# Performance work log

Measured on AMD Instinct MI355X. Metric: run time of the kernel, lower is better.

The kernel has to match this reference:

```python
"""Interleaved hybrid decoder trunk: 2 layers, layer i uses token mixer (i mod 2).

Layer 0: mLSTM matrix memory (xLSTM, chunkwise-parallel, stabilised exponential gating).
Layer 1: LongNet-style dilated causal sliding-window attention with three (window, dilation)
         head groups merged by their softmax denominators (NoPE).
Every layer: macaron pair of half-step SwiGLU FFNs around the token mixer; each sub-layer is
adaLN-modulated by the conditioning vector c (shift / scale / gate) and post-normalised with
DeepNorm residual scaling  x <- LayerNorm(alpha * x + sublayer(x)).

Inputs : x (BATCH, SEQ, D_MODEL) float32, c (BATCH, D_MODEL) float32, parameters.
Output : (BATCH, SEQ, D_MODEL).
"""
import jax, jax.numpy as jnp
from jax import lax

D_MODEL = 1024
BATCH = 16
SEQ = 4096
DEPTH = 2

N_MIXERS = 2
N_SUB = 3
D_FF = 2816
MLSTM_HEADS = 8
MLSTM_DQK = D_MODEL // (2 * MLSTM_HEADS)
MLSTM_DV = D_MODEL // MLSTM_HEADS
MLSTM_CHUNK = 64
CONV_WIDTH = 4
MLSTM_QK_COLS = 2 * MLSTM_HEADS * MLSTM_DQK
MLSTM_V_COLS = MLSTM_HEADS * MLSTM_DV
DIL_GROUPS = ((128, 1), (512, 4), (2048, 16))
N_GROUPS = len(DIL_GROUPS)
ATTN_HEADS = 8
ATTN_HEAD_DIM = D_MODEL // ATTN_HEADS
ATTN_PROJ = N_GROUPS * 3 * ATTN_HEADS * ATTN_HEAD_DIM
ALPHA = (2 * DEPTH) ** 0.25
BETA = (8 * DEPTH) ** -0.25
LN_EPS = 1e-5
RMS_EPS = 1e-6
N_MLSTM_LAYERS = (DEPTH + 1) // 2
N_ATTN_LAYERS = DEPTH // 2


def _layer_norm(x, g, b):
    xf = x.astype(jnp.float32)
    mu = xf.mean(-1, keepdims=True)
    var = jnp.square(xf - mu).mean(-1, keepdims=True)
    return ((xf - mu) * lax.rsqrt(var + LN_EPS) * g.astype(jnp.float32) + b.astype(jnp.float32)).astype(x.dtype)


def _swiglu(h, w_in, w_out):
    g, u = jnp.split(h @ w_in, 2, axis=-1)
    return (jax.nn.silu(g) * u) @ w_out


def _causal_dwconv(x, w):
    k_w, ch = w.shape
    xp = jnp.pad(x, ((0, 0), (k_w - 1, 0), (0, 0)))
    return lax.conv_general_dilated(xp, w[:, None, :].astype(x.dtype), window_strides=(1,), padding='VALID',
                                    dimension_numbers=('NWC', 'WIO', 'NWC'), feature_group_count=ch)


def _mlstm_cell_chunkwise(q, k, v, i_pre, log_f):
    B, S, H, DK = q.shape
    DV = v.shape[-1]
    L = MLSTM_CHUNK
    nc = S // L

    def chunks(t):
        return jnp.moveaxis(t.reshape((B, nc, L, H) + t.shape[3:]), 3, 1)

    qc = chunks(q.astype(jnp.float32)) * (DK ** -0.5)
    kc = chunks(k.astype(jnp.float32))
    vc = chunks(v.astype(jnp.float32))
    ig = chunks(i_pre)
    bcum = jnp.cumsum(chunks(log_f), axis=-1)
    b_last = bcum[..., -1]

    a = b_last[..., None] - bcum + ig
    m_loc = a.max(-1)
    wa = jnp.exp(a - m_loc[..., None])
    c_loc = jnp.einsum('bhcl,bhclv,bhclk->bhcvk', wa, vc, kc)
    n_loc = jnp.einsum('bhcl,bhclk->bhck', wa, kc)

    def step(carry, inp):
        c_st, n_st, m_st = carry
        cl, nl, ml, bl = inp
        m_new = jnp.maximum(bl + m_st, ml)
        sp = jnp.exp(bl + m_st - m_new)
        sl = jnp.exp(ml - m_new)
        c_new = sp[..., None, None] * c_st + sl[..., None, None] * cl
        n_new = sp[..., None] * n_st + sl[..., None] * nl
        return (c_new, n_new, m_new), (c_st, n_st, m_st)

    init = (jnp.zeros((B, H, DV, DK), jnp.float32), jnp.zeros((B, H, DK), jnp.float32),
            jnp.zeros((B, H), jnp.float32))
    xs = (jnp.moveaxis(c_loc, 2, 0), jnp.moveaxis(n_loc, 2, 0), jnp.moveaxis(m_loc, 2, 0), jnp.moveaxis(b_last, 2, 0))
    _, (c_prev, n_prev, m_prev) = lax.scan(step, init, xs)
    c_prev = jnp.moveaxis(c_prev, 0, 2)
    n_prev = jnp.moveaxis(n_prev, 0, 2)
    m_prev = jnp.moveaxis(m_prev, 0, 2)

    causal = jnp.tril(jnp.ones((L, L), dtype=bool))
    dlog = jnp.where(causal, bcum[..., :, None] - bcum[..., None, :] + ig[..., None, :], -jnp.inf)
    inter_log = bcum + m_prev[..., None]
    m = jnp.maximum(inter_log, dlog.max(-1))
    sc = jnp.einsum('bhcik,bhcjk->bhcij', qc, kc) * jnp.exp(dlog - m[..., None])
    inter_w = jnp.exp(inter_log - m)
    num = jnp.einsum('bhcij,bhcjv->bhciv', sc, vc) + inter_w[..., None] * jnp.einsum('bhcik,bhcvk->bhciv', qc, c_prev)
    den = sc.sum(-1) + inter_w * jnp.einsum('bhcik,bhck->bhci', qc, n_prev)
    h = num / jnp.maximum(jnp.abs(den), jnp.exp(-m))[..., None]
    return jnp.moveaxis(h, 1, 3).reshape(B, S, H, DV)


def _mlstm_mixer(h, w_in, gate_bias, conv_w, head_gain, w_out):
    B, S, _ = h.shape
    proj = h @ w_in
    qk = proj[..., :MLSTM_QK_COLS]
    v = proj[..., MLSTM_QK_COLS:MLSTM_QK_COLS + MLSTM_V_COLS]
    o = proj[..., MLSTM_QK_COLS + MLSTM_V_COLS:MLSTM_QK_COLS + 2 * MLSTM_V_COLS]
    gates = proj[..., MLSTM_QK_COLS + 2 * MLSTM_V_COLS:].astype(jnp.float32) + gate_bias.astype(jnp.float32)
    qk = jax.nn.silu(_causal_dwconv(qk, conv_w))
    q = qk[..., :MLSTM_QK_COLS // 2].reshape(B, S, MLSTM_HEADS, MLSTM_DQK)
    k = qk[..., MLSTM_QK_COLS // 2:].reshape(B, S, MLSTM_HEADS, MLSTM_DQK)
    v = v.reshape(B, S, MLSTM_HEADS, MLSTM_DV)
    i_pre = gates[..., :MLSTM_HEADS]
    log_f = jax.nn.log_sigmoid(gates[..., MLSTM_HEADS:])
    ht = _mlstm_cell_chunkwise(q, k, v, i_pre, log_f)
    ht = ht * lax.rsqrt(jnp.mean(jnp.square(ht), axis=-1, keepdims=True) + RMS_EPS)
    ht = ht.reshape(B, S, MLSTM_V_COLS) * head_gain.astype(jnp.float32)
    y = jax.nn.sigmoid(o.astype(jnp.float32)) * ht
    return y.astype(h.dtype) @ w_out


def _dilated_window_attention(q, k, v, window, dilation):
    B, S, H, Dh = q.shape
    blk = window // dilation
    unit = blk * dilation
    s_pad = -(-S // unit) * unit
    nb = s_pad // unit

    def to_blocks(t):
        t = jnp.pad(t.astype(jnp.float32), ((0, 0), (0, s_pad - S), (0, 0), (0, 0)))
        t = jnp.swapaxes(t.reshape(B, s_pad // dilation, dilation, H, Dh), 1, 2)
        return t.reshape(B, dilation, nb, blk, H, Dh)

    def with_prev(t):
        prev = jnp.pad(t, ((0, 0), (0, 0), (1, 0), (0, 0), (0, 0), (0, 0)))[:, :, :-1]
        return jnp.concatenate([prev, t], axis=3)

    qb = to_blocks(q)
    kc = with_prev(to_blocks(k))
    vc = with_prev(to_blocks(v))
    s = jnp.einsum('brnqhd,brnkhd->brnhqk', qb, kc) * (Dh ** -0.5)
    qi = jnp.arange(blk)[:, None]
    ki = jnp.arange(2 * blk)[None, :]
    band = (ki >= qi) & (ki <= qi + blk)
    has_prev = (jnp.arange(nb) > 0)[:, None, None] | (ki >= blk)[None]
    mask = band[None] & has_prev
    s = jnp.where(mask[:, None], s, -jnp.inf)
    mx = s.max(-1, keepdims=True)
    e = jnp.exp(s - mx)
    den = e.sum(-1)
    o = jnp.einsum('brnhqk,brnkhd->brnqhd', e, vc) / jnp.swapaxes(den, 3, 4)[..., None]
    lse = jnp.swapaxes(mx[..., 0] + jnp.log(den), 3, 4)

    def from_blocks(t):
        t = t.reshape((B, dilation, s_pad // dilation) + t.shape[4:])
        t = jnp.swapaxes(t, 1, 2).reshape((B, s_pad) + t.shape[3:])
        return t[:, :S]

    return from_blocks(o), from_blocks(lse)


def _dilated_mixer(h, w_in, w_out):
    B, S, _ = h.shape
    proj = (h @ w_in).reshape(B, S, N_GROUPS, 3, ATTN_HEADS, ATTN_HEAD_DIM)
    outs, lses = [], []
    for g, (window, dilation) in enumerate(DIL_GROUPS):
        o_g, lse_g = _dilated_window_attention(proj[:, :, g, 0], proj[:, :, g, 1], proj[:, :, g, 2], window, dilation)
        outs.append(o_g)
        lses.append(lse_g)
    wts = jax.nn.softmax(jnp.stack(lses, 0), axis=0)
    o = jnp.sum(wts[..., None] * jnp.stack(outs, 0), axis=0)
    return o.reshape(B, S, ATTN_HEADS * ATTN_HEAD_DIM).astype(h.dtype) @ w_out


def _dense(key, fan_in, shape, scale=1.0):
    return jax.random.normal(key, shape, jnp.float32) * (scale * fan_in ** -0.5)


def setup_inputs(seed: int = 0) -> dict:
    key = jax.random.key(seed)
    ks = jax.random.split(key, 20)
    na, nb_ = N_MLSTM_LAYERS, N_ATTN_LAYERS
    x = jax.random.normal(ks[0], (BATCH, SEQ, D_MODEL), jnp.float32)
    c = jax.random.normal(ks[1], (BATCH, D_MODEL), jnp.float32)
    ada_w = _dense(ks[2], D_MODEL, (DEPTH, D_MODEL, N_SUB * 3 * D_MODEL), 0.1)
    ada_b = 0.01 * jax.random.normal(ks[3], (DEPTH, N_SUB * 3 * D_MODEL), jnp.float32)
    ln_g = 1.0 + 0.02 * jax.random.normal(ks[4], (DEPTH, N_SUB, D_MODEL), jnp.float32)
    ln_b = 0.02 * jax.random.normal(ks[5], (DEPTH, N_SUB, D_MODEL), jnp.float32)
    ffn_w_in = _dense(ks[6], D_MODEL, (DEPTH, 2, D_MODEL, 2 * D_FF))
    ffn_w_out = _dense(ks[7], D_FF, (DEPTH, 2, D_FF, D_MODEL), BETA)
    mlstm_w_in = jnp.concatenate([
        _dense(ks[8], D_MODEL, (na, D_MODEL, MLSTM_QK_COLS)),
        _dense(ks[9], D_MODEL, (na, D_MODEL, MLSTM_V_COLS), BETA),
        _dense(ks[10], D_MODEL, (na, D_MODEL, MLSTM_V_COLS + 2 * MLSTM_HEADS)),
    ], axis=-1)
    mlstm_gate_bias = jnp.concatenate([
        0.1 * jax.random.normal(ks[11], (na, MLSTM_HEADS), jnp.float32),
        3.0 + 3.0 * jax.random.uniform(ks[12], (na, MLSTM_HEADS), jnp.float32),
    ], axis=-1)
    mlstm_conv_w = _dense(ks[13], CONV_WIDTH, (na, CONV_WIDTH, MLSTM_QK_COLS))
    mlstm_head_gain = 1.0 + 0.02 * jax.random.normal(ks[14], (na, MLSTM_V_COLS), jnp.float32)
    mlstm_w_out = _dense(ks[15], MLSTM_V_COLS, (na, MLSTM_V_COLS, D_MODEL), BETA)
    qkv_scale = jnp.array([1.0, 1.0, BETA], jnp.float32)[:, None]
    attn_w_in = (_dense(ks[16], D_MODEL, (nb_, D_MODEL, N_GROUPS, 3, ATTN_HEADS * ATTN_HEAD_DIM)) * qkv_scale
                 ).reshape(nb_, D_MODEL, ATTN_PROJ)
    attn_w_out = _dense(ks[17], ATTN_HEADS * ATTN_HEAD_DIM, (nb_, ATTN_HEADS * ATTN_HEAD_DIM, D_MODEL), BETA)
    return {'x': x, 'c': c, 'ada_w': ada_w, 'ada_b': ada_b, 'ln_g': ln_g, 'ln_b': ln_b,
            'ffn_w_in': ffn_w_in, 'ffn_w_out': ffn_w_out, 'mlstm_w_in': mlstm_w_in,
            'mlstm_gate_bias': mlstm_gate_bias, 'mlstm_conv_w': mlstm_conv_w,
            'mlstm_head_gain': mlstm_head_gain, 'mlstm_w_out': mlstm_w_out,
            'attn_w_in': attn_w_in, 'attn_w_out': attn_w_out}


def reference(x, c, ada_w, ada_b, ln_g, ln_b, ffn_w_in, ffn_w_out, mlstm_w_in, mlstm_gate_bias,
              mlstm_conv_w, mlstm_head_gain, mlstm_w_out, attn_w_in, attn_w_out):
    B = x.shape[0]
    cond = jax.nn.silu(c)
    for layer in range(DEPTH):
        mod = (cond @ ada_w[layer] + ada_b[layer]).reshape(B, N_SUB, 3, 1, D_MODEL)

        def modulate(h, s):
            return h * (1.0 + mod[:, s, 1]) + mod[:, s, 0]

        def post(h, out, s, weight):
            return _layer_norm(ALPHA * h + weight * (1.0 + mod[:, s, 2]) * out, ln_g[layer, s], ln_b[layer, s])

        x = post(x, _swiglu(modulate(x, 0), ffn_w_in[layer, 0], ffn_w_out[layer, 0]), 0, 0.5)
        j = layer // N_MIXERS
        if layer % N_MIXERS == 0:
            y = _mlstm_mixer(modulate(x, 1), mlstm_w_in[j], mlstm_gate_bias[j], mlstm_conv_w[j],
                             mlstm_head_gain[j], mlstm_w_out[j])
        else:
            y = _dilated_mixer(modulate(x, 1), attn_w_in[j], attn_w_out[j])
        x = post(x, y, 1, 1.0)
        x = post(x, _swiglu(modulate(x, 2), ffn_w_in[layer, 1], ffn_w_out[layer, 1]), 2, 0.5)
    return x
```

## Files before the change

kernel.hip:

```cpp
#include <hip/hip_runtime.h>
#include <hip/hip_cooperative_groups.h>
#include <cstdio>
#include <cstdint>
namespace cg = cooperative_groups;
namespace pg8 {
#define PG8_LAS __attribute__((address_space(3)))
typedef unsigned short bf16_t;
typedef short bf16x8 __attribute__((ext_vector_type(8)));
typedef float f32x4 __attribute__((ext_vector_type(4)));
typedef unsigned u32x4 __attribute__((ext_vector_type(4)));
constexpr int BM = 256, BK = 64, HALF = 128, HTB = HALF * BK * 2  , STAGE_BYTES = 8 * HTB, NXCD = 8, WGM = 8;

__host__ __device__ __forceinline__ int lds_byte(int r, int c) { const int st = (r >> 4) * 2 + (c >> 5), rr = r & 15, cc = c & 31, ob = rr * 64 + cc * 2; return st * 1024 + (ob ^ (((ob >> 9) & 1) << 5)); }
__host__ __device__ __forceinline__ void stage_rc(int b, int& R, int& C) { const int st = b / 1024, sb = b % 1024, swz = sb ^ (((sb >> 9) & 1) << 5); R = (st >> 1) * 16 + swz / 64; C = (st & 1) * 32 + (swz % 64) / 2; }
__host__ __device__ __forceinline__ int perm32(int rho) { const int n = rho >> 4, i = rho & 15; return 8 * (i >> 2) + 4 * n + (i & 3); }

struct Unit { int pm, pn; };
struct Gemm { const bf16_t* A; const bf16_t* Bt; int M, N, K; };

struct StaticOrder {
    int nM, nN, nwg, G, c;
    __host__ __device__ void init(int M, int N, int G_, int c_) { nM = M / BM; nN = N / BM; nwg = nM * nN; G = G_; c = c_; }
    __host__ __device__ bool next(int i, Unit& u) const {
        const long L = (long)i * G + c; if (L >= nwg) return false;
        int wgid = (int)L; { const int q = nwg / NXCD, r = nwg % NXCD, xcd = wgid % NXCD, off = wgid / NXCD; wgid = (xcd < r ? xcd * (q + 1) : r * (q + 1) + (xcd - r) * q) + off; }
        const int nig = WGM * nN, gid = wgid / nig, fm = gid * WGM, gsz = (nM - fm) < WGM ? (nM - fm) : WGM;
        u.pm = fm + ((wgid % nig) % gsz); u.pn = (wgid % nig) / gsz; return true;
    }
    __device__ __forceinline__ void a_ready(const Unit&) const {}
    __device__ __forceinline__ void done(const Unit&) const {}
};

__device__ __forceinline__ unsigned cvt_pk_bf16(float lo, float hi) { unsigned r; asm volatile("v_cvt_pk_bf16_f32 %0, %1, %2" : "=v"(r) : "v"(lo), "v"(hi)); return r; }
typedef float f32x2 __attribute__((ext_vector_type(2)));
template <class Epi, class Sched, bool ALIGN_EPI = false, bool SP2 = false>
__device__ __forceinline__ void gemm_phase(PG8_LAS unsigned char* lds, const Gemm g, const Sched& S, const Epi& E) {
    int tid_l = threadIdx.x; asm volatile("" : "+v"(tid_l)); const int tid = tid_l, wid = __builtin_amdgcn_readfirstlane(tid >> 6), lane = tid & 63, wr = wid >> 2, wc = wid & 3, fr = lane & 15, fq = lane >> 4;
    const int K = g.K, nt = K / BK;
    unsigned voffA[2], voffB[2];
#pragma unroll
    for (int i = 0; i < 2; ++i) { int R, C; stage_rc(tid * 16 + i * 8192, R, C); const int Rb = Epi::PERM ? ((R & ~31) + perm32(R & 31)) : R;
        voffA[i] = (unsigned)(R * K + C) * 2u; voffB[i] = (unsigned)(Rb * K + C) * 2u; }
    const size_t kstep = (size_t)(BK * 2);
    const size_t hstep = (size_t)HALF * K * 2;
    const size_t tstep = 2 * hstep;
    const unsigned ldsw = (unsigned)wid * 1024u;
    const int aoff = lds_byte(wr * 64 + fr, fq * 8), boff = lds_byte(wc * 32 + fr, fq * 8);
#define PG8_SA(b, h) (((b) * 2 + (h)) * HTB)
#define PG8_SB(b, h) ((4 + (b) * 2 + (h)) * HTB)
#define PG8_STAGE(bufoff, gbase, voff) do { _Pragma("unroll") for (int _i = 0; _i < 2; ++_i) \
        __builtin_amdgcn_global_load_lds((const unsigned*)((const char*)(gbase) + (voff)[_i]), (PG8_LAS unsigned*)(lds + (bufoff) + ldsw + _i * 8192), 16, 0, 0); } while (0)
#define PG8_LDA(dst, b, h) do { _Pragma("unroll") for (int m = 0; m < 4; ++m) _Pragma("unroll") for (int k = 0; k < 2; ++k) dst[m][k] = *(const PG8_LAS bf16x8*)(lds + PG8_SA(b, h) + aoff + m * 2048 + k * 1024); } while (0)
#define PG8_LDB(dst, b, h) do { _Pragma("unroll") for (int n = 0; n < 2; ++n) _Pragma("unroll") for (int k = 0; k < 2; ++k) dst[n][k] = *(const PG8_LAS bf16x8*)(lds + PG8_SB(b, h) + boff + n * 2048 + k * 1024); } while (0)
#define PG8_MMA(ai, bj, At, Bt) do { __builtin_amdgcn_s_setprio(1); _Pragma("unroll") for (int m = 0; m < 4; ++m) _Pragma("unroll") for (int n = 0; n < 2; ++n) _Pragma("unroll") for (int k = 0; k < 2; ++k) \
        acc[ai][bj][m][n] = __builtin_amdgcn_mfma_f32_16x16x32_bf16(Bt[n][k], At[m][k], acc[ai][bj][m][n], 0, 0, 0); __builtin_amdgcn_s_setprio(0); } while (0)
#define PG8_WAIT_V(n) asm volatile("s_waitcnt vmcnt(" #n ")" ::: "memory")
#define PG8_WAIT_L(n) asm volatile("s_waitcnt lgkmcnt(" #n ")" ::: "memory")
#define PG8_BAR __builtin_amdgcn_s_barrier()
#define PG8_SCHED __builtin_amdgcn_sched_barrier(0)
    Unit cur, nxt; int ui = 0;
    if (!S.next(0, cur)) return;
    f32x4 acc[2][2][4][2];
#pragma unroll
    for (int a = 0; a < 2; ++a)
#pragma unroll
        for (int b = 0; b < 2; ++b)
#pragma unroll
            for (int m = 0; m < 4; ++m)
#pragma unroll
                for (int n = 0; n < 2; ++n) acc[a][b][m][n] = (f32x4){0.f, 0.f, 0.f, 0.f};
    bf16x8 At[4][2], B0[2][2], B1[2][2];
    const char* cA = (const char*)g.A + (size_t)cur.pm * tstep; const char* cB = (const char*)g.Bt + (size_t)cur.pn * tstep;
    S.a_ready(cur);
    if constexpr (SP2) {
        PG8_STAGE(PG8_SB(0, 0), cB, voffB); PG8_STAGE(PG8_SB(0, 1), cB + hstep, voffB); PG8_STAGE(PG8_SA(0, 0), cA, voffA); PG8_STAGE(PG8_SA(0, 1), cA + hstep, voffA);
        if (wr == 1) PG8_BAR;
        PG8_WAIT_V(2); PG8_BAR;
        PG8_STAGE(PG8_SB(1, 0), cB + kstep, voffB); PG8_STAGE(PG8_SA(1, 0), cA + kstep, voffA); PG8_STAGE(PG8_SB(1, 1), cB + hstep + kstep, voffB);
        PG8_WAIT_V(6); PG8_BAR;
    } else {
        PG8_STAGE(PG8_SB(0, 0), cB, voffB); PG8_STAGE(PG8_SA(0, 0), cA, voffA); PG8_STAGE(PG8_SB(0, 1), cB + hstep, voffB); PG8_STAGE(PG8_SA(0, 1), cA + hstep, voffA);
        if (wr == 1) PG8_BAR;
        PG8_WAIT_V(4); PG8_BAR;
        PG8_STAGE(PG8_SB(1, 0), cB + kstep, voffB); PG8_STAGE(PG8_SA(1, 0), cA + kstep, voffA); PG8_STAGE(PG8_SB(1, 1), cB + hstep + kstep, voffB);
        PG8_WAIT_V(6); PG8_BAR;
    }
    for (;;) {
        const bool has_next = S.next(ui + 1, nxt);
        const char* nA = has_next ? (const char*)g.A + (size_t)nxt.pm * tstep : cA; const char* nB = has_next ? (const char*)g.Bt + (size_t)nxt.pn * tstep : cB;
        for (int t = 0; t < nt; t += 2) {
            const bool last = (t == nt - 2);
            const char* a1 = cA + (size_t)(t + 1) * kstep;
            const char* a2 = last ? nA : cA + (size_t)(t + 2) * kstep; const char* b2 = last ? nB : cB + (size_t)(t + 2) * kstep;
            const char* a3 = a2 + kstep; const char* b3 = b2 + kstep;
            if (last && has_next) S.a_ready(nxt);
            if constexpr (SP2) {
            PG8_LDB(B0, 0, 0); PG8_LDB(B1, 0, 1); PG8_SCHED; PG8_LDA(At, 0, 0); PG8_STAGE(PG8_SA(1, 1), a1 + hstep, voffA);
            PG8_WAIT_V(8); PG8_WAIT_L(0); PG8_BAR; PG8_MMA(0, 0, At, B0); PG8_MMA(0, 1, At, B1); PG8_BAR; PG8_SCHED;
            PG8_LDA(At, 0, 1); PG8_STAGE(PG8_SB(0, 0), b2, voffB); PG8_STAGE(PG8_SB(0, 1), b2 + hstep, voffB); PG8_STAGE(PG8_SA(0, 0), a2, voffA);
            PG8_WAIT_V(8); PG8_WAIT_L(0); PG8_BAR; PG8_MMA(1, 0, At, B0); PG8_MMA(1, 1, At, B1); PG8_BAR; PG8_SCHED;
            PG8_LDB(B0, 1, 0); PG8_LDB(B1, 1, 1); PG8_SCHED; PG8_LDA(At, 1, 0); PG8_STAGE(PG8_SA(0, 1), a2 + hstep, voffA);
            PG8_WAIT_V(8); PG8_WAIT_L(0); PG8_BAR; PG8_MMA(0, 0, At, B0); PG8_MMA(0, 1, At, B1); PG8_BAR; PG8_SCHED;
            PG8_LDA(At, 1, 1); PG8_STAGE(PG8_SB(1, 0), b3, voffB); PG8_STAGE(PG8_SB(1, 1), b3 + hstep, voffB); PG8_STAGE(PG8_SA(1, 0), a3, voffA);
            PG8_WAIT_V(8); PG8_WAIT_L(0); PG8_BAR; PG8_MMA(1, 0, At, B0); PG8_MMA(1, 1, At, B1); PG8_BAR; PG8_SCHED;
            } else {
            PG8_LDB(B0, 0, 0); PG8_SCHED; PG8_LDA(At, 0, 0); PG8_STAGE(PG8_SA(1, 1), a1 + hstep, voffA);
            PG8_WAIT_L(8); PG8_BAR; PG8_WAIT_L(0); PG8_MMA(0, 0, At, B0); PG8_BAR; PG8_SCHED;
            PG8_LDB(B1, 0, 1); PG8_STAGE(PG8_SB(0, 0), b2, voffB);
            PG8_BAR; PG8_WAIT_L(0); PG8_MMA(0, 1, At, B1); PG8_BAR;
            PG8_LDA(At, 0, 1); PG8_STAGE(PG8_SA(0, 0), a2, voffA);
            PG8_BAR; PG8_WAIT_L(0); PG8_MMA(1, 0, At, B0); PG8_BAR; PG8_SCHED;
            PG8_STAGE(PG8_SB(0, 1), b2 + hstep, voffB);
            PG8_WAIT_V(6); PG8_BAR; PG8_MMA(1, 1, At, B1); PG8_BAR;
            PG8_LDB(B0, 1, 0); PG8_SCHED; PG8_LDA(At, 1, 0); PG8_STAGE(PG8_SA(0, 1), a2 + hstep, voffA);
            PG8_WAIT_L(8); PG8_BAR; PG8_WAIT_L(0); PG8_MMA(0, 0, At, B0); PG8_BAR; PG8_SCHED;
            PG8_LDB(B1, 1, 1); PG8_STAGE(PG8_SB(1, 0), b3, voffB);
            PG8_BAR; PG8_WAIT_L(0); PG8_MMA(0, 1, At, B1); PG8_BAR;
            PG8_LDA(At, 1, 1); PG8_STAGE(PG8_SA(1, 0), a3, voffA);
            PG8_BAR; PG8_WAIT_L(0); PG8_MMA(1, 0, At, B0); PG8_BAR; PG8_SCHED;
            PG8_STAGE(PG8_SB(1, 1), b3 + hstep, voffB);
            PG8_WAIT_V(6); PG8_BAR; PG8_MMA(1, 1, At, B1); PG8_BAR;
            }
        }
        if constexpr (ALIGN_EPI) { if (wr == 0) PG8_BAR; }
        if constexpr (!Epi::AFTER_DRAIN) { E(acc, cur, wr, wc, fr, fq); S.done(cur); }
        if (!has_next) break;
#pragma unroll
        for (int a = 0; a < 2; ++a)
#pragma unroll
            for (int b = 0; b < 2; ++b)
#pragma unroll
                for (int m = 0; m < 4; ++m)
#pragma unroll
                    for (int n = 0; n < 2; ++n) acc[a][b][m][n] = (f32x4){0.f, 0.f, 0.f, 0.f};
        cur = nxt; cA = nA; cB = nB; ++ui;
        if constexpr (ALIGN_EPI) { if (wr == 1) PG8_BAR; }
    }
    PG8_WAIT_V(0);
    if constexpr (!ALIGN_EPI) { if (wr == 0) PG8_BAR; }
    PG8_BAR;
    if constexpr (Epi::AFTER_DRAIN) { E.fused(acc, cur, wr, wc, fr, fq, lds, wid, lane); S.done(cur); }
#undef PG8_SA
#undef PG8_SB
#undef PG8_STAGE
#undef PG8_LDA
#undef PG8_LDB
#undef PG8_MMA
#undef PG8_WAIT_V
#undef PG8_WAIT_L
#undef PG8_BAR
#undef PG8_SCHED
}
}

constexpr int NB = 16, SEQ = 4096, DM = 1024, DFF = 2816, T = NB * SEQ, NMOD = 9216;
constexpr float ALPHA_F = 1.41421356237309515f;
constexpr float LN_EPS_F = 1e-5f, RMS_EPS_F = 1e-6f;
constexpr size_t MiB = 1u << 20;
constexpr size_t OFF_MOD = 1 * MiB;
constexpr size_t OFF_STATS = 3 * MiB;
constexpr size_t OFF_LSE = 8 * MiB;
constexpr size_t OFF_W1 = 12 * MiB;
constexpr size_t OFF_W2 = 56 * MiB;
constexpr size_t OFF_WM = 78 * MiB;
constexpr size_t OFF_WMO = 85 * MiB;
constexpr size_t OFF_WA = 87 * MiB;
constexpr size_t OFF_WAO = 105 * MiB;
constexpr size_t OFF_H = 108 * MiB;
constexpr size_t OFF_Y = 236 * MiB;
constexpr size_t OFF_R = 364 * MiB;
constexpr size_t WS_END = 940 * MiB;
constexpr int LDS_BYTES = 135168;

typedef unsigned short bf16_t;
typedef short bf16x8 __attribute__((ext_vector_type(8)));
typedef float f32x4 __attribute__((ext_vector_type(4)));
typedef float f32x2 __attribute__((ext_vector_type(2)));
typedef unsigned u32x4 __attribute__((ext_vector_type(4)));
typedef unsigned u32x2 __attribute__((ext_vector_type(2)));
typedef short s16x4 __attribute__((ext_vector_type(4)));
#define LASQ __attribute__((address_space(3)))

__device__ __forceinline__ unsigned f2bf(float f) { unsigned u = __float_as_uint(f); return (u + 0x7fffu + ((u >> 16) & 1u)) >> 16; }
__device__ __forceinline__ unsigned pk2(float lo, float hi) { return pg8::cvt_pk_bf16(lo, hi); }
__device__ __forceinline__ float bf2f(unsigned short h) { return __uint_as_float(((unsigned)h) << 16); }
__device__ __forceinline__ float bflo(unsigned w) { return __uint_as_float(w << 16); }
__device__ __forceinline__ float bfhi(unsigned w) { return __uint_as_float(w & 0xffff0000u); }
__device__ __forceinline__ float wave_sum(float v) {
#pragma unroll
    for (int o = 1; o < 64; o <<= 1) v += __shfl_xor(v, o);
    return v;
}
__device__ __forceinline__ float wave_max(float v) {
#pragma unroll
    for (int o = 1; o < 64; o <<= 1) v = fmaxf(v, __shfl_xor(v, o));
    return v;
}
__device__ __forceinline__ float silu_f(float g) { return g * __builtin_amdgcn_rcpf(1.f + __expf(-g)); }
__device__ __forceinline__ float sigmoid_f(float g) { return __builtin_amdgcn_rcpf(1.f + __expf(-g)); }

struct Args { const float* in[15]; float* out; unsigned char* ws; int ph_lo, ph_hi; };

struct EpiSwiGLU {
    static constexpr bool PERM = true, AFTER_DRAIN = false;
    bf16_t* act;
    __device__ __forceinline__ void operator()(const f32x4 (&acc)[2][2][4][2], const pg8::Unit& u, int wr, int wc, int fr, int fq) const {
        const int row0 = u.pm * 256 + wr * 64 + fr, col0 = u.pn * 128 + wc * 32 + 8 * fq;
#pragma unroll
        for (int ai = 0; ai < 2; ++ai)
#pragma unroll
            for (int m = 0; m < 4; ++m) {
                bf16_t* p = act + (size_t)(row0 + ai * 128 + m * 16) * DFF + col0;
                const f32x4 g0 = acc[ai][0][m][0], g1 = acc[ai][0][m][1], u0 = acc[ai][1][m][0], u1 = acc[ai][1][m][1];
                u32x4 w;
                w.x = pk2(silu_f(g0[0]) * u0[0], silu_f(g0[1]) * u0[1]); w.y = pk2(silu_f(g0[2]) * u0[2], silu_f(g0[3]) * u0[3]);
                w.z = pk2(silu_f(g1[0]) * u1[0], silu_f(g1[1]) * u1[1]); w.w = pk2(silu_f(g1[2]) * u1[2], silu_f(g1[3]) * u1[3]);
                *(u32x4*)p = w;
            }
    }
};
struct EpiResidual {
    static constexpr bool PERM = false, AFTER_DRAIN = false;
    const float* vin; float* vout; const float* stats; const float* lng; const float* lnb; const float* gate; float wgt; int has_ln;
    __device__ __forceinline__ void operator()(const f32x4 (&acc)[2][2][4][2], const pg8::Unit& u, int wr, int wc, int fr, int fq) const {
        const int b = (u.pm * 256) >> 12;
        const int colb = u.pn * 256 + wc * 32 + 4 * fq;
        const float* gp = gate + (size_t)b * NMOD + colb;
#pragma unroll
        for (int bj = 0; bj < 2; ++bj)
#pragma unroll
            for (int n = 0; n < 2; ++n) {
                const int co = bj * 128 + n * 16;
                f32x4 gt = *(const f32x4*)(gp + co); gt = (gt + 1.0f) * wgt;
                f32x4 lg = (f32x4){ALPHA_F, ALPHA_F, ALPHA_F, ALPHA_F}, lb = (f32x4){0.f, 0.f, 0.f, 0.f};
                if (has_ln) { lg = *(const f32x4*)(lng + colb + co) * ALPHA_F; lb = *(const f32x4*)(lnb + colb + co) * ALPHA_F; }
#pragma unroll
                for (int ai = 0; ai < 2; ++ai)
#pragma unroll
                    for (int m = 0; m < 4; ++m) {
                        const int row = u.pm * 256 + ai * 128 + wr * 64 + m * 16 + fr;
                        const size_t off = (size_t)row * DM + colb + co;
                        f32x4 x = *(const f32x4*)(vin + off);
                        if (has_ln) { const f32x2 st = *(const f32x2*)(stats + 2 * (size_t)row); x = (x - st.x) * st.y; }
                        const f32x4 o = x * lg + lb + gt * acc[ai][bj][m][n];
                        *(f32x4*)(vout + off) = o;
                    }
            }
    }
};
struct EpiStoreBf16 {
    static constexpr bool PERM = true, AFTER_DRAIN = false;
    bf16_t* O; int ldc;
    __device__ __forceinline__ void operator()(const f32x4 (&acc)[2][2][4][2], const pg8::Unit& u, int wr, int wc, int fr, int fq) const {
        const int row0 = u.pm * 256 + wr * 64 + fr, col0 = u.pn * 256 + wc * 32 + 8 * fq;
#pragma unroll
        for (int ai = 0; ai < 2; ++ai)
#pragma unroll
            for (int m = 0; m < 4; ++m) {
                bf16_t* p = O + (size_t)(row0 + ai * 128 + m * 16) * ldc + col0;
#pragma unroll
                for (int bj = 0; bj < 2; ++bj) {
                    const f32x4 v0 = acc[ai][bj][m][0], v1 = acc[ai][bj][m][1];
                    u32x4 w; w.x = pk2(v0[0], v0[1]); w.y = pk2(v0[2], v0[3]); w.z = pk2(v1[0], v1[1]); w.w = pk2(v1[2], v1[3]);
                    *(u32x4*)(p + bj * 128) = w;
                }
            }
    }
};

__device__ __forceinline__ void transpose_item(const float* W, int K, int N, bf16_t* WT, int item, int nblk, bool perm_w1, bool qscale, float* scr, int lane) {
    const int kb = item / nblk, nb = item % nblk, k0 = 64 * kb, n0 = 32 * nb;
    const int ncol = n0 + (lane & 31);
#pragma unroll 8
    for (int i = 0; i < 32; ++i) { const int kk = 2 * i + (lane >> 5); scr[kk * 33 + (lane & 31)] = (ncol < N) ? W[(size_t)(k0 + kk) * N + ncol] : 0.f; }
    asm volatile("s_waitcnt lgkmcnt(0)" ::: "memory");
    int rbase = n0;
    if (perm_w1) rbase = (n0 < DFF) ? 256 * (n0 >> 7) + (n0 & 127) : 256 * ((n0 - DFF) >> 7) + 128 + ((n0 - DFF) & 127);
    const int c = lane & 7;
    const float sc = (qscale && (n0 % 3072) < 1024) ? 0.08838834764831845f * 1.4426950408889634f : 1.0f;
#pragma unroll
    for (int j = 0; j < 4; ++j) {
        const int n = (lane >> 3) + 8 * j; const float* s = scr + (8 * c) * 33 + n;
        u32x4 o; o.x = pk2(s[0 * 33] * sc, s[1 * 33] * sc); o.y = pk2(s[2 * 33] * sc, s[3 * 33] * sc); o.z = pk2(s[4 * 33] * sc, s[5 * 33] * sc); o.w = pk2(s[6 * 33] * sc, s[7 * 33] * sc);
        *(u32x4*)(WT + (size_t)(rbase + n) * K + k0 + 8 * c) = o;
    }
    asm volatile("s_waitcnt lgkmcnt(0)" ::: "memory");
}

__device__ __forceinline__ void p0_phase(const Args& a, unsigned char* lds, int tid, int lane, int wave) {
    float* sc = (float*)lds;
    float* red = (float*)(lds + 65536);
    const float* cin = a.in[1];
    for (int i = tid; i < 16 * 1024; i += 512) { const float v = cin[i]; sc[i] = silu_f(v); }
    __syncthreads();
    float* mod = (float*)(a.ws + OFF_MOD);
    for (int item = blockIdx.x; item < 288; item += gridDim.x) {
        const int l = item / 144, n0 = (item % 144) * 64;
        const float* W = a.in[2] + (size_t)l * 1024 * NMOD + n0 + lane;
        float acc[16];
#pragma unroll
        for (int b = 0; b < 16; ++b) acc[b] = 0.f;
        const int kb = wave * 128;
#pragma unroll 2
        for (int k = kb; k < kb + 128; k += 4) {
            const float w0 = W[(size_t)k * NMOD], w1 = W[(size_t)(k + 1) * NMOD], w2 = W[(size_t)(k + 2) * NMOD], w3 = W[(size_t)(k + 3) * NMOD];
#pragma unroll
            for (int b = 0; b < 16; ++b) { const f32x4 s = *(const f32x4*)(sc + b * 1024 + k); acc[b] += s[0] * w0 + s[1] * w1 + s[2] * w2 + s[3] * w3; }
        }
#pragma unroll
        for (int b = 0; b < 16; ++b) red[(wave * 16 + b) * 64 + lane] = acc[b];
        __syncthreads();
        for (int o = tid; o < 1024; o += 512) {
            const int b = o >> 6, n = o & 63; float s = 0.f;
#pragma unroll
            for (int w = 0; w < 8; ++w) s += red[(w * 16 + b) * 64 + n];
            mod[(size_t)(l * 16 + b) * NMOD + n0 + n] = s + a.in[3][l * NMOD + n0 + n];
        }
        __syncthreads();
    }
    float* scr = (float*)(lds + wave * 8448);
    const int gw = blockIdx.x * 8 + wave, NGW = gridDim.x * 8;
    constexpr int I_W1 = 16 * 176, I_W2 = 44 * 32, I_WM = 16 * 97, I_SQ = 16 * 32, I_WA = 16 * 288;
    constexpr int NITEMS = 4 * I_W1 + 4 * I_W2 + I_WM + I_SQ + I_WA + I_SQ;
    for (int it = gw; it < NITEMS; it += NGW) {
        int r = it;
        if (r < 4 * I_W1) { const int mi = r / I_W1; transpose_item(a.in[6] + (size_t)mi * 1024 * 5632, 1024, 5632, (bf16_t*)(a.ws + OFF_W1) + (size_t)mi * 5632 * 1024, r % I_W1, 176, true, false, scr, lane); continue; } r -= 4 * I_W1;
        if (r < 4 * I_W2) { const int mi = r / I_W2; transpose_item(a.in[7] + (size_t)mi * 2816 * 1024, 2816, 1024, (bf16_t*)(a.ws + OFF_W2) + (size_t)mi * 1024 * 2816, r % I_W2, 32, false, false, scr, lane); continue; } r -= 4 * I_W2;
        if (r < I_WM) { transpose_item(a.in[8], 1024, 3088, (bf16_t*)(a.ws + OFF_WM), r, 97, false, false, scr, lane); continue; } r -= I_WM;
        if (r < I_SQ) { transpose_item(a.in[12], 1024, 1024, (bf16_t*)(a.ws + OFF_WMO), r, 32, false, false, scr, lane); continue; } r -= I_SQ;
        if (r < I_WA) { transpose_item(a.in[13], 1024, 9216, (bf16_t*)(a.ws + OFF_WA), r, 288, false, true, scr, lane); continue; } r -= I_WA;
        transpose_item(a.in[14], 1024, 1024, (bf16_t*)(a.ws + OFF_WAO), r, 32, false, false, scr, lane);
    }
    for (int row = 3104 + gw; row < 3328; row += NGW) {
        u32x4* p = (u32x4*)((bf16_t*)(a.ws + OFF_WM) + (size_t)row * 1024);
        p[lane] = (u32x4){0u, 0u, 0u, 0u}; p[64 + lane] = (u32x4){0u, 0u, 0u, 0u};
    }
}

__device__ __forceinline__ void lnmod_phase(const float* vin, int has_ln, const float* lng, const float* lnb, const float* modl, int s,
                                            bf16_t* hout, float* stats, int lane, int wave) {
    const int gw = blockIdx.x * 8 + wave, NGW = gridDim.x * 8;
    const int NG = T / 4, gpw = (NG + NGW - 1) / NGW;
    for (int gi = gw * gpw; gi < (gw + 1) * gpw && gi < NG; ++gi) {
        const int m0 = gi * 4, b = m0 >> 12;
        f32x4 v[4][4];
#pragma unroll
        for (int r = 0; r < 4; ++r) {
            const f32x4* xr = (const f32x4*)(vin + (size_t)(m0 + r) * DM) + lane;
#pragma unroll
            for (int j = 0; j < 4; ++j) v[r][j] = xr[64 * j];
        }
        const f32x4* shp = (const f32x4*)(modl + (size_t)b * NMOD + (s * 3 + 0) * DM) + lane;
        const f32x4* scp = (const f32x4*)(modl + (size_t)b * NMOD + (s * 3 + 1) * DM) + lane;
        f32x4 sc4[4], sh4[4];
#pragma unroll
        for (int j = 0; j < 4; ++j) { sc4[j] = scp[64 * j] + 1.0f; sh4[j] = shp[64 * j]; }
        if (has_ln) {
            f32x4 g4[4], b4[4];
#pragma unroll
            for (int j = 0; j < 4; ++j) { g4[j] = ((const f32x4*)lng)[lane + 64 * j]; b4[j] = ((const f32x4*)lnb)[lane + 64 * j]; }
#pragma unroll
            for (int j = 0; j < 4; ++j) { sh4[j] = b4[j] * sc4[j] + sh4[j]; sc4[j] = g4[j] * sc4[j]; }
#pragma unroll
            for (int r = 0; r < 4; ++r) {
                float sm = 0.f;
#pragma unroll
                for (int j = 0; j < 4; ++j) sm += (v[r][j][0] + v[r][j][1]) + (v[r][j][2] + v[r][j][3]);
                const float mean = wave_sum(sm) * (1.f / DM); float s2 = 0.f;
#pragma unroll
                for (int j = 0; j < 4; ++j) { v[r][j] = v[r][j] - mean; s2 += (v[r][j][0] * v[r][j][0] + v[r][j][1] * v[r][j][1]) + (v[r][j][2] * v[r][j][2] + v[r][j][3] * v[r][j][3]); }
                const float rstd = 1.f / sqrtf(wave_sum(s2) * (1.f / DM) + LN_EPS_F);
                if (lane == 0) *(f32x2*)(stats + 2 * (size_t)(m0 + r)) = (f32x2){mean, rstd};
#pragma unroll
                for (int j = 0; j < 4; ++j) v[r][j] = v[r][j] * rstd;
            }
        }
#pragma unroll
        for (int r = 0; r < 4; ++r) {
            u32x2* o8 = (u32x2*)(hout + (size_t)(m0 + r) * DM) + lane;
#pragma unroll
            for (int j = 0; j < 4; ++j) {
                const f32x4 h = v[r][j] * sc4[j] + sh4[j];
                o8[64 * j] = (u32x2){pk2(h[0], h[1]), pk2(h[2], h[3])};
            }
        }
    }
}
__device__ __forceinline__ void final_ln_phase(float* v_io, const float* lng, const float* lnb, int lane, int wave) {
    const int gw = blockIdx.x * 8 + wave, NGW = gridDim.x * 8;
    const int NG = T / 4, gpw = (NG + NGW - 1) / NGW;
    for (int gi = gw * gpw; gi < (gw + 1) * gpw && gi < NG; ++gi) {
        const int m0 = gi * 4;
        f32x4 v[4][4];
#pragma unroll
        for (int r = 0; r < 4; ++r) {
            const f32x4* xr = (const f32x4*)(v_io + (size_t)(m0 + r) * DM) + lane;
#pragma unroll
            for (int j = 0; j < 4; ++j) v[r][j] = xr[64 * j];
        }
        f32x4 g4[4], b4[4];
#pragma unroll
        for (int j = 0; j < 4; ++j) { g4[j] = ((const f32x4*)lng)[lane + 64 * j]; b4[j] = ((const f32x4*)lnb)[lane + 64 * j]; }
#pragma unroll
        for (int r = 0; r < 4; ++r) {
            float sm = 0.f;
#pragma unroll
            for (int j = 0; j < 4; ++j) sm += (v[r][j][0] + v[r][j][1]) + (v[r][j][2] + v[r][j][3]);
            const float mean = wave_sum(sm) * (1.f / DM); float s2 = 0.f;
#pragma unroll
            for (int j = 0; j < 4; ++j) { v[r][j] = v[r][j] - mean; s2 += (v[r][j][0] * v[r][j][0] + v[r][j][1] * v[r][j][1]) + (v[r][j][2] * v[r][j][2] + v[r][j][3] * v[r][j][3]); }
            const float rstd = 1.f / sqrtf(wave_sum(s2) * (1.f / DM) + LN_EPS_F);
            f32x4* xo = (f32x4*)(v_io + (size_t)(m0 + r) * DM) + lane;
#pragma unroll
            for (int j = 0; j < 4; ++j) xo[64 * j] = v[r][j] * rstd * g4[j] + b4[j];
        }
    }
}

__device__ __forceinline__ bf16x8 lds_b128(const unsigned char* p) { return *(const bf16x8*)p; }
__device__ __forceinline__ void mlstm_phase(const Args& a, unsigned char* lds, int tid, int lane, int wave) {
    const bf16_t* P = (const bf16_t*)(a.ws + OFF_R);
    constexpr int PLD = 3328;
    bf16_t* Y = (bf16_t*)(a.ws + OFF_Y);
    const float* gbias = a.in[9]; const float* convw = a.in[10]; const float* gain = a.in[11];
    unsigned char* Qs = lds;
    unsigned char* Ks = lds + 9216;
    unsigned char* KwT = lds + 18432;
    unsigned char* VsT = lds + 27648;
    unsigned char* Cb = lds + 46080;
    unsigned char* Pm = lds + 64512;
    float* fl = (float*)(lds + 81920);
    float* rowT = fl;
    float* colT = fl + 64;
    float* mL = fl + 128;
    float* nL = fl + 192;
    float* denL = fl + 256;
    float* ssqL = fl + 320;
    const int fr = lane & 15, fq = lane >> 4;
    const int it = wave >> 1, wh = wave & 1;
    for (int unit = blockIdx.x; unit < 128; unit += gridDim.x) {
        const int b = unit >> 3, h = unit & 7;
        f32x4 Cacc[4];
#pragma unroll
        for (int kt = 0; kt < 4; ++kt) Cacc[kt] = (f32x4){0.f, 0.f, 0.f, 0.f};
        float nreg = 0.f, m_prev = 0.f;
        __syncthreads();
        for (int i = tid; i < 128 * 72 / 2; i += 512) ((unsigned*)Cb)[i] = 0u;
        if (tid < 64) nL[tid] = 0.f;
        const int isk = wave & 1, kk = lane, tq = wave >> 1;
        const int gcol = isk * 512 + h * 64 + kk;
        const float cw0 = convw[gcol], cw1 = convw[1024 + gcol], cw2 = convw[2048 + gcol], cw3 = convw[3072 + gcol];
        const float gb_i = gbias[h], gb_f = gbias[8 + h];
        for (int c = 0; c < 64; ++c) {
            const int t0 = c * 64; const size_t rowbase = (size_t)b * SEQ + t0;
            const float ig = bf2f(P[(rowbase + lane) * PLD + 3072 + h]) + gb_i;
            const float fp = bf2f(P[(rowbase + lane) * PLD + 3080 + h]) + gb_f;
            const float lf = fminf(fp, 0.f) - log1pf(__expf(-fabsf(fp)));
            float bc = lf;
#pragma unroll
            for (int o = 1; o < 64; o <<= 1) { const float t = __shfl_up(bc, o); if (lane >= o) bc += t; }
            const float blast = __shfl(bc, 63);
            const float av = blast - bc + ig;
            const float mloc = wave_max(av);
            const float mnew = fmaxf(blast + m_prev, mloc);
            const float sp = __expf(blast + m_prev - mnew);
            const float wa = __expf(av - mnew);
            float pmx = ig - bc;
#pragma unroll
            for (int o = 1; o < 64; o <<= 1) { const float t = __shfl_up(pmx, o); if (lane >= o) pmx = fmaxf(pmx, t); }
            const float mi = fmaxf(bc + m_prev, bc + pmx);
            const float iw = __expf(bc + m_prev - mi);
            if (wave == 0) { rowT[lane] = bc - mi; colT[lane] = ig - bc; mL[lane] = mi; }
            {
                float x[19];
                const bf16_t* pu = P + (size_t)b * SEQ * PLD;
#pragma unroll
                for (int e = 0; e < 19; ++e) {
                    const int tt = t0 + 16 * tq - 3 + e;
                    const unsigned off = (unsigned)(tt < 0 ? 0 : tt) * (unsigned)PLD + (unsigned)gcol;
                    const float xv = bf2f(pu[off]);
                    x[e] = (tt >= 0) ? xv : 0.f;
                }
#pragma unroll
                for (int e = 0; e < 16; ++e) {
                    const int j = 16 * tq + e;
                    float y = cw0 * x[e] + cw1 * x[e + 1] + cw2 * x[e + 2] + cw3 * x[e + 3];
                    y = silu_f(y);
                    if (!isk) {
                        const float qs = y * 0.125f; const float iwj = __shfl(iw, j);
                        *(bf16_t*)(Qs + (j * 72 + kk) * 2) = (bf16_t)f2bf(qs);
                        *(bf16_t*)(Pm + (j * 136 + 64 + kk) * 2) = (bf16_t)f2bf(iwj * qs);
                    } else {
                        const float waj = __shfl(wa, j);
                        *(bf16_t*)(Ks + (j * 72 + kk) * 2) = (bf16_t)f2bf(y);
                        *(bf16_t*)(KwT + (kk * 72 + j) * 2) = (bf16_t)f2bf(waj * y);
                    }
                }
                const u32x4* vp = (const u32x4*)(P + (rowbase + lane) * PLD + 1024 + h * 128 + 16 * wave);
                const u32x4 va = vp[0], vb = vp[1];
                const unsigned vw[8] = {va.x, va.y, va.z, va.w, vb.x, vb.y, vb.z, vb.w};
#pragma unroll
                for (int e = 0; e < 8; ++e) {
                    *(bf16_t*)(VsT + ((16 * wave + 2 * e) * 72 + lane) * 2) = (bf16_t)(vw[e] & 0xffffu);
                    *(bf16_t*)(VsT + ((16 * wave + 2 * e + 1) * 72 + lane) * 2) = (bf16_t)(vw[e] >> 16);
                }
            }
            __syncthreads();
#pragma unroll
            for (int jj2 = 0; jj2 < 2; ++jj2) {
                const int jt = 2 * wh + jj2;
                f32x4 s = (f32x4){0.f, 0.f, 0.f, 0.f};
#pragma unroll
                for (int ks = 0; ks < 2; ++ks) {
                    const bf16x8 kf = lds_b128(Ks + ((16 * jt + fr) * 72 + 32 * ks + 8 * fq) * 2);
                    const bf16x8 qf = lds_b128(Qs + ((16 * it + fr) * 72 + 32 * ks + 8 * fq) * 2);
                    s = __builtin_amdgcn_mfma_f32_16x16x32_bf16(kf, qf, s, 0, 0, 0);
                }
                const int i = 16 * it + fr; const float rt = rowT[i];
                float p[4];
#pragma unroll
                for (int e = 0; e < 4; ++e) { const int j = 16 * jt + 4 * fq + e; p[e] = (j <= i) ? s[e] * __expf(rt + colT[j]) : 0.f; }
                *(u32x2*)(Pm + (i * 136 + 16 * jt + 4 * fq) * 2) = (u32x2){pk2(p[0], p[1]), pk2(p[2], p[3])};
            }
            __syncthreads();
            f32x4 nacc[4];
#pragma unroll
            for (int v4 = 0; v4 < 4; ++v4) {
                const int vt = 4 * wh + v4; f32x4 acc = (f32x4){0.f, 0.f, 0.f, 0.f};
#pragma unroll
                for (int ks = 0; ks < 4; ++ks) {
                    const bf16x8 af = (ks < 2) ? lds_b128(VsT + ((16 * vt + fr) * 72 + 32 * ks + 8 * fq) * 2)
                                               : lds_b128(Cb + ((16 * vt + fr) * 72 + 32 * (ks - 2) + 8 * fq) * 2);
                    const bf16x8 bfr = lds_b128(Pm + ((16 * it + fr) * 136 + 32 * ks + 8 * fq) * 2);
                    acc = __builtin_amdgcn_mfma_f32_16x16x32_bf16(af, bfr, acc, 0, 0, 0);
                }
                nacc[v4] = acc;
            }
            if (wave == 0) {
                float d = 0.f;
#pragma unroll 2
                for (int q8 = 0; q8 < 16; ++q8) {
                    const u32x4 w = *(const u32x4*)(Pm + (lane * 136 + 8 * q8) * 2);
                    if (q8 < 8) d += (bflo(w.x) + bfhi(w.x)) + (bflo(w.y) + bfhi(w.y)) + (bflo(w.z) + bfhi(w.z)) + (bflo(w.w) + bfhi(w.w));
                    else { const float* np = nL + 8 * (q8 - 8);
                        d += bflo(w.x) * np[0] + bfhi(w.x) * np[1] + bflo(w.y) * np[2] + bfhi(w.y) * np[3] + bflo(w.z) * np[4] + bfhi(w.z) * np[5] + bflo(w.w) * np[6] + bfhi(w.w) * np[7]; }
                }
                denL[lane] = d;
                float ns = 0.f;
#pragma unroll 2
                for (int q8 = 0; q8 < 8; ++q8) {
                    const u32x4 w = *(const u32x4*)(KwT + (lane * 72 + 8 * q8) * 2);
                    ns += (bflo(w.x) + bfhi(w.x)) + (bflo(w.y) + bfhi(w.y)) + (bflo(w.z) + bfhi(w.z)) + (bflo(w.w) + bfhi(w.w));
                }
                nreg = sp * nreg + ns;
            }
#pragma unroll
            for (int kt = 0; kt < 4; ++kt) {
                f32x4 cc = Cacc[kt] * sp;
#pragma unroll
                for (int ks = 0; ks < 2; ++ks) {
                    const bf16x8 af = lds_b128(VsT + ((16 * wave + fr) * 72 + 32 * ks + 8 * fq) * 2);
                    const bf16x8 bfr = lds_b128(KwT + ((16 * kt + fr) * 72 + 32 * ks + 8 * fq) * 2);
                    cc = __builtin_amdgcn_mfma_f32_16x16x32_bf16(af, bfr, cc, 0, 0, 0);
                }
                Cacc[kt] = cc;
            }
            __syncthreads();
#pragma unroll
            for (int kt = 0; kt < 4; ++kt)
#pragma unroll
                for (int e = 0; e < 4; ++e) *(bf16_t*)(Cb + ((16 * wave + 4 * fq + e) * 72 + 16 * kt + fr) * 2) = (bf16_t)f2bf(Cacc[kt][e]);
            if (wave == 0) nL[lane] = nreg;
            const int irow = 16 * it + fr;
            const float dn = fmaxf(fabsf(denL[irow]), __expf(-mL[irow]));
            const float rdn = 1.0f / dn;
            float sq = 0.f;
#pragma unroll
            for (int v4 = 0; v4 < 4; ++v4) { nacc[v4] = nacc[v4] * rdn; sq += (nacc[v4][0] * nacc[v4][0] + nacc[v4][1] * nacc[v4][1]) + (nacc[v4][2] * nacc[v4][2] + nacc[v4][3] * nacc[v4][3]); }
            sq += __shfl_xor(sq, 16); sq += __shfl_xor(sq, 32);
            if (fq == 0) ssqL[irow * 2 + wh] = sq;
            __syncthreads();
            const float rn = 1.0f / sqrtf((ssqL[irow * 2] + ssqL[irow * 2 + 1]) * (1.f / 128.f) + RMS_EPS_F);
#pragma unroll
            for (int v4 = 0; v4 < 4; ++v4) {
                const int v = 16 * (4 * wh + v4) + 4 * fq;
                const u32x2 ow = *(const u32x2*)(P + (rowbase + irow) * PLD + 2048 + h * 128 + v);
                const f32x4 gn = *(const f32x4*)(gain + h * 128 + v);
                const float y0 = sigmoid_f(bflo(ow.x)) * nacc[v4][0] * rn * gn[0], y1 = sigmoid_f(bfhi(ow.x)) * nacc[v4][1] * rn * gn[1];
                const float y2 = sigmoid_f(bflo(ow.y)) * nacc[v4][2] * rn * gn[2], y3 = sigmoid_f(bfhi(ow.y)) * nacc[v4][3] * rn * gn[3];
                *(u32x2*)(Y + (rowbase + irow) * 1024 + h * 128 + v) = (u32x2){pk2(y0, y1), pk2(y2, y3)};
            }
            m_prev = mnew;
        }
    }
}

struct AttnUnit { int bl, g, h, dil, r, u0, hasprev; };
__device__ __forceinline__ AttnUnit attn_decode(int ui) {
    AttnUnit U; const int tile = ui & 31; U.h = (ui >> 5) & 7; const int rest = ui >> 8; U.g = rest % 3; U.bl = rest / 3;
    U.dil = (U.g == 0) ? 1 : (U.g == 1 ? 4 : 16);
    const int lpr = SEQ / U.dil, pos0 = 128 * tile; U.r = pos0 / lpr; U.u0 = pos0 % lpr; U.hasprev = (U.u0 > 0) ? 1 : 0;
    return U;
}
__device__ __forceinline__ s16x4 lds_tr(const unsigned char* p) {
    typedef short v4i16_t __attribute__((ext_vector_type(4)));
    return __builtin_bit_cast(s16x4, __builtin_amdgcn_ds_read_tr16_b64_v4i16((LASQ v4i16_t*)(p)));
}
__device__ __forceinline__ void attn_phase(const Args& a, unsigned char* lds, int tid, int lane, int wave) {
    bf16_t* QKV = (bf16_t*)(a.ws + OFF_R);
    float* lse = (float*)(a.ws + OFF_LSE);
    unsigned char* Kl = lds;
    unsigned char* Vl = lds + 34816;
    const int fr = lane & 15, fq = lane >> 4;
    const int NU = 8 * 3 * 8 * 32, GS = gridDim.x;
    int ui = blockIdx.x;
    if (ui >= NU) return;
    AttnUnit U = attn_decode(ui);
    int st = U.hasprev ? 0 : 1;
    u32x4 kreg[4], vreg[4];
    bf16x8 qnext[4], qf[4];
    auto load_stage = [&](const AttnUnit& X, int stg) {
        const int ub = X.u0 + (stg ? 0 : -128);
        const size_t cb = (size_t)X.g * 3072 + X.h * 128;
#pragma unroll
        for (int q = 0; q < 4; ++q) {
            const int cid = tid + 512 * q, key = cid >> 4, part = cid & 15;
            const size_t row = (size_t)X.bl * SEQ + (size_t)(ub + key) * X.dil + X.r;
            const bf16_t* p = QKV + row * 9216 + cb + part * 8;
            kreg[q] = *(const u32x4*)(p + 1024); vreg[q] = *(const u32x4*)(p + 2048);
        }
    };
    auto load_q = [&](const AttnUnit& X) {
        const size_t row = (size_t)X.bl * SEQ + (size_t)(X.u0 + 16 * wave + fr) * X.dil + X.r;
        const bf16_t* p = QKV + row * 9216 + (size_t)X.g * 3072 + X.h * 128 + 8 * fq;
#pragma unroll
        for (int ks = 0; ks < 4; ++ks) qnext[ks] = *(const bf16x8*)(p + 32 * ks);
    };
    load_stage(U, st); load_q(U);
    float mrow = -1e30f, lrow = 0.f;
    f32x4 oacc[8];
    bool first = true;
    for (;;) {
        AttnUnit Un = U; int stn; bool validn = true, firstn = false;
        if (st == 0) stn = 1;
        else { const int uin = ui + GS; if (uin < NU) { Un = attn_decode(uin); stn = Un.hasprev ? 0 : 1; firstn = true; } else { validn = false; stn = 1; } }
        __syncthreads();
#pragma unroll
        for (int q = 0; q < 4; ++q) {
            const int cid = tid + 512 * q, key = cid >> 4, part = cid & 15;
            *(u32x4*)(Kl + key * 272 + part * 16) = kreg[q];
            *(u32x4*)(Vl + key * 288 + part * 16) = vreg[q];
        }
        if (first) {
#pragma unroll
            for (int ks = 0; ks < 4; ++ks) qf[ks] = qnext[ks];
            mrow = -1e30f; lrow = 0.f;
#pragma unroll
            for (int vt = 0; vt < 8; ++vt) oacc[vt] = (f32x4){0.f, 0.f, 0.f, 0.f};
        }
        __syncthreads();
        if (validn) { load_stage(Un, stn); if (firstn) load_q(Un); }
        const int plo = (st == 0) ? (wave >> 1) : 0, phi = (st == 0) ? 3 : (wave >> 1);
        const int iq = 16 * wave + fr;
        for (int p = plo; p <= phi; ++p) {
            f32x4 s[2];
#pragma unroll
            for (int k2 = 0; k2 < 2; ++k2) {
                f32x4 acc = (f32x4){0.f, 0.f, 0.f, 0.f};
#pragma unroll
                for (int ks = 0; ks < 4; ++ks) {
                    const bf16x8 kf = *(const bf16x8*)(Kl + (32 * p + 16 * k2 + fr) * 272 + (32 * ks + 8 * fq) * 2);
                    acc = __builtin_amdgcn_mfma_f32_16x16x32_bf16(kf, qf[ks], acc, 0, 0, 0);
                }
                s[k2] = acc;
            }
            float mx = -1e30f;
#pragma unroll
            for (int k2 = 0; k2 < 2; ++k2)
#pragma unroll
                for (int e = 0; e < 4; ++e) {
                    const int j = 32 * p + 16 * k2 + 4 * fq + e;
                    const bool ok = (st == 0) ? (j >= iq) : (j <= iq);
                    s[k2][e] = ok ? s[k2][e] : -1e30f;
                    mx = fmaxf(mx, s[k2][e]);
                }
            mx = fmaxf(mx, __shfl_xor(mx, 16)); mx = fmaxf(mx, __shfl_xor(mx, 32));
            const float mnew = fmaxf(mrow, mx);
            const float alpha = __builtin_amdgcn_exp2f(mrow - mnew);
            float ps = 0.f; float pe[8];
#pragma unroll
            for (int k2 = 0; k2 < 2; ++k2)
#pragma unroll
                for (int e = 0; e < 4; ++e) { const float pv = __builtin_amdgcn_exp2f(s[k2][e] - mnew); pe[4 * k2 + e] = pv; ps += pv; }
            lrow = lrow * alpha + ps; mrow = mnew;
            const u32x4 pw = (u32x4){pk2(pe[0], pe[1]), pk2(pe[2], pe[3]), pk2(pe[4], pe[5]), pk2(pe[6], pe[7])};
            const bf16x8 pfrag = __builtin_bit_cast(bf16x8, pw);
            const unsigned char* vb0 = Vl + (32 * p + 4 * fq + (fr >> 2)) * 288 + (4 * (fr & 3)) * 2;
#pragma unroll
            for (int vt = 0; vt < 8; ++vt) {
                const s16x4 lo = lds_tr(vb0 + 32 * vt);
                const s16x4 hi = lds_tr(vb0 + 16 * 288 + 32 * vt);
                const bf16x8 vf = (bf16x8){lo[0], lo[1], lo[2], lo[3], hi[0], hi[1], hi[2], hi[3]};
                oacc[vt] = __builtin_amdgcn_mfma_f32_16x16x32_bf16(vf, pfrag, oacc[vt] * alpha, 0, 0, 0);
            }
        }
        if (st == 1) {
            float lt = lrow; lt += __shfl_xor(lt, 16); lt += __shfl_xor(lt, 32);
            const float inv = 1.0f / lt;
            const size_t row = (size_t)U.bl * SEQ + (size_t)(U.u0 + iq) * U.dil + U.r;
            bf16_t* op = QKV + row * 9216 + (size_t)U.g * 3072 + U.h * 128 + 4 * fq;
#pragma unroll
            for (int vt = 0; vt < 8; ++vt) { const f32x4 o = oacc[vt] * inv; *(u32x2*)(op + 16 * vt) = (u32x2){pk2(o[0], o[1]), pk2(o[2], o[3])}; }
            if (fq == 0) lse[((size_t)U.g * 32768 + row) * 8 + U.h] = (mrow + __builtin_amdgcn_logf(lt)) * 0.6931471805599453f;
        }
        if (!validn) break;
        if (st == 1) ui += GS;
        first = firstn; U = Un; st = stn;
    }
}
__device__ __forceinline__ void attn_merge_phase(const Args& a, int half, int lane, int wave) {
    const bf16_t* QKV = (const bf16_t*)(a.ws + OFF_R);
    const float* lse = (const float*)(a.ws + OFF_LSE);
    bf16_t* Y = (bf16_t*)(a.ws + OFF_Y) + (size_t)half * 32768 * 1024;
    const int gw = blockIdx.x * 8 + wave, NGW = gridDim.x * 8;
    const int hh = lane >> 3, d0 = (lane & 7) * 16;
    for (int rl = gw; rl < 32768; rl += NGW) {
        float ls[3], mx = -1e30f;
#pragma unroll
        for (int g = 0; g < 3; ++g) { ls[g] = lse[((size_t)g * 32768 + rl) * 8 + hh]; mx = fmaxf(mx, ls[g]); }
        float w[3], ws = 0.f;
#pragma unroll
        for (int g = 0; g < 3; ++g) { w[g] = __expf(ls[g] - mx); ws += w[g]; }
        const float iws = 1.0f / ws;
        float o[16];
#pragma unroll
        for (int e = 0; e < 16; ++e) o[e] = 0.f;
#pragma unroll
        for (int g = 0; g < 3; ++g) {
            const u32x4* p = (const u32x4*)(QKV + (size_t)rl * 9216 + g * 3072 + hh * 128 + d0);
            const u32x4 x0 = p[0], x1 = p[1]; const float wg = w[g] * iws;
            const unsigned xw[8] = {x0.x, x0.y, x0.z, x0.w, x1.x, x1.y, x1.z, x1.w};
#pragma unroll
            for (int e = 0; e < 8; ++e) { o[2 * e] += wg * bflo(xw[e]); o[2 * e + 1] += wg * bfhi(xw[e]); }
        }
        u32x4* yp = (u32x4*)(Y + (size_t)rl * 1024 + hh * 128 + d0);
        yp[0] = (u32x4){pk2(o[0], o[1]), pk2(o[2], o[3]), pk2(o[4], o[5]), pk2(o[6], o[7])};
        yp[1] = (u32x4){pk2(o[8], o[9]), pk2(o[10], o[11]), pk2(o[12], o[13]), pk2(o[14], o[15])};
    }
}

template <class Epi> __device__ __forceinline__ void run_gemm(unsigned char* lds, const bf16_t* A, const bf16_t* Bt, int M, int N, int K, const Epi& E) {
    pg8::Gemm g{A, Bt, M, N, K}; pg8::StaticOrder S; S.init(M, N, (int)gridDim.x, (int)blockIdx.x);
    pg8::gemm_phase<Epi, pg8::StaticOrder, true, true>((PG8_LAS unsigned char*)lds, g, S, E);
}
#ifndef RPT
#define RPT 0
#endif
#ifndef EN
#define EN 0xFFFF
#endif
enum { PT_P0 = 0, PT_LNMOD, PT_G1, PT_RES, PT_MPROJ, PT_MCELL, PT_QKV, PT_ATT, PT_MERGE, PT_FINAL };
constexpr int N_PHASES = 26;
__device__ __forceinline__ void phase_desc(int ph, int& type, int& l, int& s, int& x) {
    type = PT_P0; l = 0; s = 0; x = 0;
    switch (ph) {
        case 0: type = PT_P0; break;
        case 1: type = PT_LNMOD; l = 0; s = 0; break;
        case 2: type = PT_G1; l = 0; x = 0; break;
        case 3: type = PT_RES; l = 0; s = 0; break;
        case 4: type = PT_LNMOD; l = 0; s = 1; break;
        case 5: type = PT_MPROJ; break;
        case 6: type = PT_MCELL; break;
        case 7: type = PT_RES; l = 0; s = 1; break;
        case 8: type = PT_LNMOD; l = 0; s = 2; break;
        case 9: type = PT_G1; l = 0; x = 1; break;
        case 10: type = PT_RES; l = 0; s = 2; break;
        case 11: type = PT_LNMOD; l = 1; s = 0; break;
        case 12: type = PT_G1; l = 1; x = 0; break;
        case 13: type = PT_RES; l = 1; s = 0; break;
        case 14: type = PT_LNMOD; l = 1; s = 1; break;
        case 15: type = PT_QKV; x = 0; break;
        case 16: type = PT_ATT; x = 0; break;
        case 17: type = PT_MERGE; x = 0; break;
        case 18: type = PT_QKV; x = 1; break;
        case 19: type = PT_ATT; x = 1; break;
        case 20: type = PT_MERGE; x = 1; break;
        case 21: type = PT_RES; l = 1; s = 1; break;
        case 22: type = PT_LNMOD; l = 1; s = 2; break;
        case 23: type = PT_G1; l = 1; x = 1; break;
        case 24: type = PT_RES; l = 1; s = 2; break;
        default: type = PT_FINAL; break;
    }
}

__global__ void __launch_bounds__(512, 2) fwd_kernel(Args a_unused) {
#if defined(__HIP_DEVICE_COMPILE__)
    extern __shared__ __attribute__((aligned(16))) unsigned char lds[];
    cg::grid_group grid = cg::this_grid();
    typedef __attribute__((address_space(4))) const Args* KArgsPtr;
    KArgsPtr ap = (KArgsPtr)__builtin_amdgcn_kernarg_segment_ptr();
    const int ph_lo = ap->ph_lo;
    for (int ph = ph_lo; ; ++ph) {
        asm volatile("" : "+s"(ap));
        Args a;
#pragma unroll
        for (int i = 0; i < 15; ++i) a.in[i] = ap->in[i];
        a.out = ap->out; a.ws = ap->ws; a.ph_lo = ap->ph_lo; a.ph_hi = ap->ph_hi;
        int tid_l = threadIdx.x; asm volatile("" : "+v"(tid_l));
        const int tid = tid_l, lane = tid & 63, wave = __builtin_amdgcn_readfirstlane(tid >> 6);
        unsigned char* ws = a.ws;
        float* mod = (float*)(ws + OFF_MOD); float* stats = (float*)(ws + OFF_STATS);
        const float* x_in = a.in[0]; const float* lng = a.in[4]; const float* lnb = a.in[5];
        float* v = a.out;
        bf16_t* H = (bf16_t*)(ws + OFF_H); bf16_t* Yb = (bf16_t*)(ws + OFF_Y); bf16_t* R = (bf16_t*)(ws + OFF_R);
        if (ph >= a.ph_hi) break;
        int type, l, s, x;
#if RPT
        { int c = 0, bp = 0;
          for (; bp < N_PHASES; ++bp) { phase_desc(bp, type, l, s, x); const int n = ((RPT >> type) & 1) ? 2 : 1; if (ph < c + n) break; c += n; } }
#else
        phase_desc(ph, type, l, s, x);
#endif
        const int q = 3 * l + s;
        const int has_ln = (q > 0) ? 1 : 0;
        const float* pg = lng + (size_t)(q > 0 ? q - 1 : 0) * DM; const float* pb = lnb + (size_t)(q > 0 ? q - 1 : 0) * DM;
        const float* vin = (q > 0) ? (const float*)v : x_in;
        const float* modl = mod + (size_t)l * 16 * NMOD;
        if (type == PT_P0 && (EN >> PT_P0 & 1)) {
            p0_phase(a, lds, tid, lane, wave);
        } else if (type == PT_LNMOD && (EN >> PT_LNMOD & 1)) {
            lnmod_phase(vin, has_ln, pg, pb, modl, s, H, stats, lane, wave);
        } else if (type == PT_G1 && (EN >> PT_G1 & 1)) {
            EpiSwiGLU E{R};
            run_gemm(lds, H, (const bf16_t*)(ws + OFF_W1) + (size_t)(l * 2 + x) * 5632 * 1024, T, 5632, 1024, E);
        } else if (type == PT_RES && (EN >> PT_RES & 1)) {
            const bf16_t* A; const bf16_t* Bt; int K; float wgt;
            if (s == 1) { A = Yb; Bt = (const bf16_t*)(ws + (l == 0 ? OFF_WMO : OFF_WAO)); K = 1024; wgt = 1.0f; }
            else { A = R; Bt = (const bf16_t*)(ws + OFF_W2) + (size_t)(l * 2 + (s >> 1)) * 1024 * 2816; K = 2816; wgt = 0.5f; }
            EpiResidual E{vin, v, stats, pg, pb, modl + (s * 3 + 2) * DM, wgt, has_ln};
            run_gemm(lds, A, Bt, T, 1024, K, E);
        } else if (type == PT_MPROJ && (EN >> PT_MPROJ & 1)) {
            EpiStoreBf16 E{R, 3328};
            run_gemm(lds, H, (const bf16_t*)(ws + OFF_WM), T, 3328, 1024, E);
        } else if (type == PT_MCELL && (EN >> PT_MCELL & 1)) {
            mlstm_phase(a, lds, tid, lane, wave);
        } else if (type == PT_QKV && (EN >> PT_QKV & 1)) {
            EpiStoreBf16 E{R, 9216};
            run_gemm(lds, H + (size_t)x * 32768 * 1024, (const bf16_t*)(ws + OFF_WA), 32768, 9216, 1024, E);
        } else if (type == PT_ATT && (EN >> PT_ATT & 1)) {
            attn_phase(a, lds, tid, lane, wave);
        } else if (type == PT_MERGE && (EN >> PT_MERGE & 1)) {
            attn_merge_phase(a, x, lane, wave);
        } else {
            final_ln_phase(v, lng + 5 * DM, lnb + 5 * DM, lane, wave);
        }
        asm volatile("" : "+s"(ap));
        if (ph + 1 < ap->ph_hi) grid.sync();
    }
#endif
}

#ifndef MK_SPLIT
#define MK_SPLIT 0
#endif
extern "C" void kernel_launch(void* const* d_in, const int* in_sizes, int n_in, void* d_out, int out_size, void* d_ws, size_t ws_size, hipStream_t stream) {
    static int grid = 0;
    if (grid == 0) {
        if (n_in != 15 || out_size != T * DM || ws_size < WS_END) { fprintf(stderr, "kernel_launch: unexpected shapes (n_in %d out %d ws %zu)\n", n_in, out_size, ws_size); grid = -1; return; }
        int dev = 0, cus = 0, per_cu = 0;
        (void)hipGetDevice(&dev);
        (void)hipDeviceGetAttribute(&cus, hipDeviceAttributeMultiprocessorCount, dev);
        if (hipFuncSetAttribute((const void*)fwd_kernel, hipFuncAttributeMaxDynamicSharedMemorySize, LDS_BYTES) != hipSuccess) { fprintf(stderr, "kernel_launch: hipFuncSetAttribute failed\n"); grid = -1; return; }
        if (hipOccupancyMaxActiveBlocksPerMultiprocessor(&per_cu, (const void*)fwd_kernel, 512, LDS_BYTES) != hipSuccess || per_cu < 1) { fprintf(stderr, "kernel_launch: occupancy query says %d\n", per_cu); per_cu = 1; }
        (void)hipGetLastError();
        if (cus <= 0) cus = 256;
        grid = cus * 1;
    }
    if (grid < 0) return;
    Args a{};
    for (int i = 0; i < 15; ++i) a.in[i] = (const float*)d_in[i];
    a.out = (float*)d_out; a.ws = (unsigned char*)d_ws;
#if MK_SPLIT
    for (int ph = 0; ph < N_PHASES; ++ph) {
        a.ph_lo = ph; a.ph_hi = ph + 1;
        void* args[] = {&a};
        hipError_t e = hipLaunchCooperativeKernel((const void*)fwd_kernel, dim3(grid), dim3(512), args, LDS_BYTES, stream);
        if (e != hipSuccess) { fprintf(stderr, "kernel_launch: cooperative launch failed: %s\n", hipGetErrorString(e)); break; }
    }
#else
    a.ph_lo = 0; a.ph_hi = N_PHASES;
#if RPT
    { const int cnt[10] = {1, 6, 4, 6, 1, 1, 2, 2, 2, 1}; for (int t = 0; t < 10; ++t) if ((RPT >> t) & 1) a.ph_hi += cnt[t]; }
#endif
    void* args[] = {&a};
    hipError_t e = hipLaunchCooperativeKernel((const void*)fwd_kernel, dim3(grid), dim3(512), args, LDS_BYTES, stream);
    if (e != hipSuccess) fprintf(stderr, "kernel_launch: cooperative launch failed: %s (grid %d)\n", hipGetErrorString(e), grid);
#endif
}
```

Before: 8.787 ms.

## Add XCD-hierarchical grid barrier and software-pipeline mLSTM cell chunk loads

Replaces every grid.sync after the first phase with a custom two-level barrier: atomic counters per XCD, then a top-level counter across XCDs, with spin timeouts. The barrier words live in workspace that is zeroed by a memset on every launch. The mLSTM phase now precomputes the gate cumulative sums and prefix maxima for all chunks up front, register-prefetches raw q/k, v and output-gate data one to two chunks ahead, and stages conv inputs in LDS with a halo. The denominator and normaliser reductions are spread across all waves instead of wave 0. These changes aim to cut grid-sync latency and global-load stalls in the serial chunk loop, at the cost of more LDS, an extra memset, and a hand-written barrier that carries correctness risk.

```diff
diff --git a/kernel.hip b/kernel.hip
--- a/kernel.hip
+++ b/kernel.hip
@@ -170,7 +170,7 @@
 constexpr size_t OFF_Y = 236 * MiB;
 constexpr size_t OFF_R = 364 * MiB;
 constexpr size_t WS_END = 940 * MiB;
-constexpr int LDS_BYTES = 135168;
+constexpr int LDS_BYTES = 155648;
 
 typedef unsigned short bf16_t;
 typedef short bf16x8 __attribute__((ext_vector_type(8)));
@@ -200,6 +200,7 @@
 __device__ __forceinline__ float sigmoid_f(float g) { return __builtin_amdgcn_rcpf(1.f + __expf(-g)); }
 
 struct Args { const float* in[15]; float* out; unsigned char* ws; int ph_lo, ph_hi; };
+struct DArgs : Args { int bid, nbk; };
 
 struct EpiSwiGLU {
     static constexpr bool PERM = true, AFTER_DRAIN = false;
@@ -287,14 +288,14 @@
     asm volatile("s_waitcnt lgkmcnt(0)" ::: "memory");
 }
 
-__device__ __forceinline__ void p0_phase(const Args& a, unsigned char* lds, int tid, int lane, int wave) {
+__device__ __forceinline__ void p0_phase(const DArgs& a, unsigned char* lds, int tid, int lane, int wave) {
     float* sc = (float*)lds;
     float* red = (float*)(lds + 65536);
     const float* cin = a.in[1];
     for (int i = tid; i < 16 * 1024; i += 512) { const float v = cin[i]; sc[i] = silu_f(v); }
     __syncthreads();
     float* mod = (float*)(a.ws + OFF_MOD);
-    for (int item = blockIdx.x; item < 288; item += gridDim.x) {
+    for (int item = a.bid; item < 288; item += a.nbk) {
         const int l = item / 144, n0 = (item % 144) * 64;
         const float* W = a.in[2] + (size_t)l * 1024 * NMOD + n0 + lane;
         float acc[16];
@@ -319,7 +320,7 @@
         __syncthreads();
     }
     float* scr = (float*)(lds + wave * 8448);
-    const int gw = blockIdx.x * 8 + wave, NGW = gridDim.x * 8;
+    const int gw = a.bid * 8 + wave, NGW = a.nbk * 8;
     constexpr int I_W1 = 16 * 176, I_W2 = 44 * 32, I_WM = 16 * 97, I_SQ = 16 * 32, I_WA = 16 * 288;
     constexpr int NITEMS = 4 * I_W1 + 4 * I_W2 + I_WM + I_SQ + I_WA + I_SQ;
     for (int it = gw; it < NITEMS; it += NGW) {
@@ -338,8 +339,8 @@
 }
 
 __device__ __forceinline__ void lnmod_phase(const float* vin, int has_ln, const float* lng, const float* lnb, const float* modl, int s,
-                                            bf16_t* hout, float* stats, int lane, int wave) {
-    const int gw = blockIdx.x * 8 + wave, NGW = gridDim.x * 8;
+                                            bf16_t* hout, float* stats, int lane, int wave, int bid, int nbk) {
+    const int gw = bid * 8 + wave, NGW = nbk * 8;
     const int NG = T / 4, gpw = (NG + NGW - 1) / NGW;
     for (int gi = gw * gpw; gi < (gw + 1) * gpw && gi < NG; ++gi) {
         const int m0 = gi * 4, b = m0 >> 12;
@@ -386,8 +387,8 @@
         }
     }
 }
-__device__ __forceinline__ void final_ln_phase(float* v_io, const float* lng, const float* lnb, int lane, int wave) {
-    const int gw = blockIdx.x * 8 + wave, NGW = gridDim.x * 8;
+__device__ __forceinline__ void final_ln_phase(float* v_io, const float* lng, const float* lnb, int lane, int wave, int bid, int nbk) {
+    const int gw = bid * 8 + wave, NGW = nbk * 8;
     const int NG = T / 4, gpw = (NG + NGW - 1) / NGW;
     for (int gi = gw * gpw; gi < (gw + 1) * gpw && gi < NG; ++gi) {
         const int m0 = gi * 4;
@@ -418,7 +419,7 @@
 }
 
 __device__ __forceinline__ bf16x8 lds_b128(const unsigned char* p) { return *(const bf16x8*)p; }
-__device__ __forceinline__ void mlstm_phase(const Args& a, unsigned char* lds, int tid, int lane, int wave) {
+__device__ __forceinline__ void mlstm_phase(const DArgs& a, unsigned char* lds, int tid, int lane, int wave) {
     const bf16_t* P = (const bf16_t*)(a.ws + OFF_R);
     constexpr int PLD = 3328;
     bf16_t* Y = (bf16_t*)(a.ws + OFF_Y);
@@ -429,57 +430,99 @@
     unsigned char* VsT = lds + 27648;
     unsigned char* Cb = lds + 46080;
     unsigned char* Pm = lds + 64512;
-    float* fl = (float*)(lds + 81920);
+    unsigned char* rawT = lds + 81920;
+    unsigned char* halo = lds + 98304;
+    float* bcA = (float*)(lds + 99328);
+    float* cTA = bcA + 4096;
+    float* pmA = cTA + 4096;
+    float* fl = pmA + 4096;
     float* rowT = fl;
-    float* colT = fl + 64;
-    float* mL = fl + 128;
-    float* nL = fl + 192;
-    float* denL = fl + 256;
-    float* ssqL = fl + 320;
+    float* mL = fl + 64;
+    float* nL = fl + 128;
+    float* denL = fl + 192;
+    float* ssqL = fl + 256;
     const int fr = lane & 15, fq = lane >> 4;
     const int it = wave >> 1, wh = wave & 1;
-    for (int unit = blockIdx.x; unit < 128; unit += gridDim.x) {
+    for (int unit = a.bid; unit < 128; unit += a.nbk) {
         const int b = unit >> 3, h = unit & 7;
+        const bf16_t* pu = P + (size_t)b * SEQ * PLD;
         f32x4 Cacc[4];
 #pragma unroll
         for (int kt = 0; kt < 4; ++kt) Cacc[kt] = (f32x4){0.f, 0.f, 0.f, 0.f};
-        float nreg = 0.f, m_prev = 0.f;
-        __syncthreads();
-        for (int i = tid; i < 128 * 72 / 2; i += 512) ((unsigned*)Cb)[i] = 0u;
-        if (tid < 64) nL[tid] = 0.f;
+        float m_prev = 0.f;
         const int isk = wave & 1, kk = lane, tq = wave >> 1;
         const int gcol = isk * 512 + h * 64 + kk;
         const float cw0 = convw[gcol], cw1 = convw[1024 + gcol], cw2 = convw[2048 + gcol], cw3 = convw[3072 + gcol];
-        const float gb_i = gbias[h], gb_f = gbias[8 + h];
+        const int rrow = tid >> 3, rch = tid & 7;
+        const unsigned raw_off = (unsigned)rrow * PLD + (unsigned)(h * 64 + 8 * rch);
+        const unsigned v_off = (unsigned)lane * PLD + (unsigned)(1024 + h * 128 + 16 * wave);
+        const int irow = 16 * it + fr;
+        const unsigned o_off = (unsigned)irow * PLD + (unsigned)(2048 + h * 128 + 64 * wh + 4 * fq);
+        u32x4 rawreg[2], vreg[2]; u32x2 oreg[4];
+        auto load_raw = [&](int c) { const bf16_t* p = pu + (size_t)c * 64 * PLD + raw_off; rawreg[0] = *(const u32x4*)p; rawreg[1] = *(const u32x4*)(p + 512); };
+        auto load_v = [&](int c) { const bf16_t* p = pu + (size_t)c * 64 * PLD + v_off; vreg[0] = *(const u32x4*)p; vreg[1] = *(const u32x4*)(p + 8); };
+        auto load_o = [&](int c) { const bf16_t* p = pu + (size_t)c * 64 * PLD + o_off;
+#pragma unroll
+            for (int v4 = 0; v4 < 4; ++v4) oreg[v4] = *(const u32x2*)(p + 16 * v4); };
+        auto store_v = [&](int wave, int lane) {
+            const unsigned vw[8] = {vreg[0].x, vreg[0].y, vreg[0].z, vreg[0].w, vreg[1].x, vreg[1].y, vreg[1].z, vreg[1].w};
+#pragma unroll
+            for (int e = 0; e < 8; ++e) {
+                *(bf16_t*)(VsT + ((16 * wave + 2 * e) * 72 + lane) * 2) = (bf16_t)(vw[e] & 0xffffu);
+                *(bf16_t*)(VsT + ((16 * wave + 2 * e + 1) * 72 + lane) * 2) = (bf16_t)(vw[e] >> 16);
+            } };
+        load_raw(0); load_v(0); load_o(0);
+        __syncthreads();
+        {
+            const float gb_i = gbias[h], gb_f = gbias[8 + h];
+#pragma unroll 1
+            for (int q = 0; q < 8; ++q) {
+                const bf16_t* p = pu + (size_t)((wave + 8 * q) * 64 + lane) * PLD + 3072 + h;
+                const float gi = bf2f(p[0]) + gb_i, fp = bf2f(p[8]) + gb_f;
+                const float lf = fminf(fp, 0.f) - log1pf(__expf(-fabsf(fp)));
+                float bc = lf;
+#pragma unroll
+                for (int o = 1; o < 64; o <<= 1) { const float t = __shfl_up(bc, o); if (lane >= o) bc += t; }
+                const float ct = gi - bc;
+                float pmx = ct;
+#pragma unroll
+                for (int o = 1; o < 64; o <<= 1) { const float t = __shfl_up(pmx, o); if (lane >= o) pmx = fmaxf(pmx, t); }
+                const int idx = (wave + 8 * q) * 64 + lane;
+                bcA[idx] = bc; cTA[idx] = ct; pmA[idx] = pmx;
+            }
+        }
+        *(u32x4*)(rawT + rrow * 256 + rch * 16) = rawreg[0]; *(u32x4*)(rawT + rrow * 256 + 128 + rch * 16) = rawreg[1];
+        if (tid < 48) *(u32x4*)(halo + tid * 16) = (u32x4){0u, 0u, 0u, 0u};
+        store_v(wave, lane);
+        for (int i = tid; i < 128 * 72 / 2; i += 512) ((unsigned*)Cb)[i] = 0u;
+        if (tid < 64) nL[tid] = 0.f;
+        load_raw(1); load_v(1);
+        __syncthreads();
+        const int tid_o = tid;
         for (int c = 0; c < 64; ++c) {
             const int t0 = c * 64; const size_t rowbase = (size_t)b * SEQ + t0;
-            const float ig = bf2f(P[(rowbase + lane) * PLD + 3072 + h]) + gb_i;
-            const float fp = bf2f(P[(rowbase + lane) * PLD + 3080 + h]) + gb_f;
-            const float lf = fminf(fp, 0.f) - log1pf(__expf(-fabsf(fp)));
-            float bc = lf;
-#pragma unroll
-            for (int o = 1; o < 64; o <<= 1) { const float t = __shfl_up(bc, o); if (lane >= o) bc += t; }
-            const float blast = __shfl(bc, 63);
-            const float av = blast - bc + ig;
-            const float mloc = wave_max(av);
+            int tid_c = tid_o; asm volatile("" : "+v"(tid_c));
+            const int tid = tid_c, lane = tid & 63, wave = __builtin_amdgcn_readfirstlane(tid >> 6);
+            const int fr = lane & 15, fq = lane >> 4, it = wave >> 1, wh = wave & 1;
+            const int isk = wave & 1, kk = lane, tq = wave >> 1, rrow = tid >> 3, rch = tid & 7, irow = 16 * it + fr;
+            const float bc = bcA[t0 + lane], ct = cTA[t0 + lane], pmx = pmA[t0 + lane];
+            const float blast = bcA[t0 + 63];
+            const float mloc = blast + pmA[t0 + 63];
             const float mnew = fmaxf(blast + m_prev, mloc);
             const float sp = __expf(blast + m_prev - mnew);
-            const float wa = __expf(av - mnew);
-            float pmx = ig - bc;
-#pragma unroll
-            for (int o = 1; o < 64; o <<= 1) { const float t = __shfl_up(pmx, o); if (lane >= o) pmx = fmaxf(pmx, t); }
+            const float wa = __expf(blast + ct - mnew);
             const float mi = fmaxf(bc + m_prev, bc + pmx);
             const float iw = __expf(bc + m_prev - mi);
-            if (wave == 0) { rowT[lane] = bc - mi; colT[lane] = ig - bc; mL[lane] = mi; }
+            if (wave == 0) { rowT[lane] = bc - mi; mL[lane] = mi; }
             {
                 float x[19];
-                const bf16_t* pu = P + (size_t)b * SEQ * PLD;
+                const int cch = isk * 64 + kk;
 #pragma unroll
                 for (int e = 0; e < 19; ++e) {
-                    const int tt = t0 + 16 * tq - 3 + e;
-                    const unsigned off = (unsigned)(tt < 0 ? 0 : tt) * (unsigned)PLD + (unsigned)gcol;
-                    const float xv = bf2f(pu[off]);
-                    x[e] = (tt >= 0) ? xv : 0.f;
+                    const int rr = 16 * tq - 3 + e;
+                    const bf16_t hv = (e < 3) ? ((tq == 0) ? *(const bf16_t*)(halo + (e * 128 + cch) * 2) : *(const bf16_t*)(rawT + ((16 * tq - 3 + e) * 128 + cch) * 2))
+                                              : *(const bf16_t*)(rawT + (rr * 128 + cch) * 2);
+                    x[e] = bf2f(hv);
                 }
 #pragma unroll
                 for (int e = 0; e < 16; ++e) {
@@ -496,16 +539,14 @@
                         *(bf16_t*)(KwT + (kk * 72 + j) * 2) = (bf16_t)f2bf(waj * y);
                     }
                 }
-                const u32x4* vp = (const u32x4*)(P + (rowbase + lane) * PLD + 1024 + h * 128 + 16 * wave);
-                const u32x4 va = vp[0], vb = vp[1];
-                const unsigned vw[8] = {va.x, va.y, va.z, va.w, vb.x, vb.y, vb.z, vb.w};
-#pragma unroll
-                for (int e = 0; e < 8; ++e) {
-                    *(bf16_t*)(VsT + ((16 * wave + 2 * e) * 72 + lane) * 2) = (bf16_t)(vw[e] & 0xffffu);
-                    *(bf16_t*)(VsT + ((16 * wave + 2 * e + 1) * 72 + lane) * 2) = (bf16_t)(vw[e] >> 16);
-                }
             }
             __syncthreads();
+            {
+                unsigned char* d0 = rawT + rrow * 256 + rch * 16;
+                if (rrow >= 61) { *(u32x4*)(halo + (rrow - 61) * 256 + rch * 16) = *(const u32x4*)d0; *(u32x4*)(halo + (rrow - 61) * 256 + 128 + rch * 16) = *(const u32x4*)(d0 + 128); }
+                *(u32x4*)d0 = rawreg[0]; *(u32x4*)(d0 + 128) = rawreg[1];
+                load_raw(c + 2 < 64 ? c + 2 : 63);
+            }
 #pragma unroll
             for (int jj2 = 0; jj2 < 2; ++jj2) {
                 const int jt = 2 * wh + jj2;
@@ -516,10 +557,11 @@
                     const bf16x8 qf = lds_b128(Qs + ((16 * it + fr) * 72 + 32 * ks + 8 * fq) * 2);
                     s = __builtin_amdgcn_mfma_f32_16x16x32_bf16(kf, qf, s, 0, 0, 0);
                 }
-                const int i = 16 * it + fr; const float rt = rowT[i];
+                const int i = irow; const float rt = rowT[i];
+                const f32x4 c4 = *(const f32x4*)(cTA + t0 + 16 * jt + 4 * fq);
                 float p[4];
 #pragma unroll
-                for (int e = 0; e < 4; ++e) { const int j = 16 * jt + 4 * fq + e; p[e] = (j <= i) ? s[e] * __expf(rt + colT[j]) : 0.f; }
+                for (int e = 0; e < 4; ++e) { const int j = 16 * jt + 4 * fq + e; p[e] = (j <= i) ? s[e] * __expf(rt + c4[e]) : 0.f; }
                 *(u32x2*)(Pm + (i * 136 + 16 * jt + 4 * fq) * 2) = (u32x2){pk2(p[0], p[1]), pk2(p[2], p[3])};
             }
             __syncthreads();
@@ -536,23 +578,26 @@
                 }
                 nacc[v4] = acc;
             }
-            if (wave == 0) {
+            float nsum;
+            {
+                const int di = tid >> 3, dp = tid & 7;
+                const u32x4 w0 = *(const u32x4*)(Pm + (di * 136 + 16 * dp) * 2), w1 = *(const u32x4*)(Pm + (di * 136 + 16 * dp + 8) * 2);
+                const unsigned ww[8] = {w0.x, w0.y, w0.z, w0.w, w1.x, w1.y, w1.z, w1.w};
                 float d = 0.f;
-#pragma unroll 2
-                for (int q8 = 0; q8 < 16; ++q8) {
-                    const u32x4 w = *(const u32x4*)(Pm + (lane * 136 + 8 * q8) * 2);
-                    if (q8 < 8) d += (bflo(w.x) + bfhi(w.x)) + (bflo(w.y) + bfhi(w.y)) + (bflo(w.z) + bfhi(w.z)) + (bflo(w.w) + bfhi(w.w));
-                    else { const float* np = nL + 8 * (q8 - 8);
-                        d += bflo(w.x) * np[0] + bfhi(w.x) * np[1] + bflo(w.y) * np[2] + bfhi(w.y) * np[3] + bflo(w.z) * np[4] + bfhi(w.z) * np[5] + bflo(w.w) * np[6] + bfhi(w.w) * np[7]; }
+                if (dp < 4) {
+#pragma unroll
+                    for (int e = 0; e < 8; ++e) d += bflo(ww[e]) + bfhi(ww[e]);
+                } else {
+                    const float* np = nL + 16 * (dp - 4);
+#pragma unroll
+                    for (int e = 0; e < 8; ++e) d += bflo(ww[e]) * np[2 * e] + bfhi(ww[e]) * np[2 * e + 1];
                 }
-                denL[lane] = d;
-                float ns = 0.f;
-#pragma unroll 2
-                for (int q8 = 0; q8 < 8; ++q8) {
-                    const u32x4 w = *(const u32x4*)(KwT + (lane * 72 + 8 * q8) * 2);
-                    ns += (bflo(w.x) + bfhi(w.x)) + (bflo(w.y) + bfhi(w.y)) + (bflo(w.z) + bfhi(w.z)) + (bflo(w.w) + bfhi(w.w));
-                }
-                nreg = sp * nreg + ns;
+                d += __shfl_xor(d, 1); d += __shfl_xor(d, 2); d += __shfl_xor(d, 4);
+                if (dp == 0) denL[di] = d;
+                const u32x4 kw = *(const u32x4*)(KwT + (di * 72 + 8 * dp) * 2);
+                float ns = (bflo(kw.x) + bfhi(kw.x)) + (bflo(kw.y) + bfhi(kw.y)) + (bflo(kw.z) + bfhi(kw.z)) + (bflo(kw.w) + bfhi(kw.w));
+                ns += __shfl_xor(ns, 1); ns += __shfl_xor(ns, 2); ns += __shfl_xor(ns, 4);
+                nsum = ns;
             }
 #pragma unroll
             for (int kt = 0; kt < 4; ++kt) {
@@ -570,8 +615,8 @@
             for (int kt = 0; kt < 4; ++kt)
 #pragma unroll
                 for (int e = 0; e < 4; ++e) *(bf16_t*)(Cb + ((16 * wave + 4 * fq + e) * 72 + 16 * kt + fr) * 2) = (bf16_t)f2bf(Cacc[kt][e]);
-            if (wave == 0) nL[lane] = nreg;
-            const int irow = 16 * it + fr;
+            if ((tid & 7) == 0) nL[tid >> 3] = sp * nL[tid >> 3] + nsum;
+            store_v(wave, lane); load_v(c + 2 < 64 ? c + 2 : 63);
             const float dn = fmaxf(fabsf(denL[irow]), __expf(-mL[irow]));
             const float rdn = 1.0f / dn;
             float sq = 0.f;
@@ -584,12 +629,13 @@
 #pragma unroll
             for (int v4 = 0; v4 < 4; ++v4) {
                 const int v = 16 * (4 * wh + v4) + 4 * fq;
-                const u32x2 ow = *(const u32x2*)(P + (rowbase + irow) * PLD + 2048 + h * 128 + v);
+                const u32x2 ow = oreg[v4];
                 const f32x4 gn = *(const f32x4*)(gain + h * 128 + v);
                 const float y0 = sigmoid_f(bflo(ow.x)) * nacc[v4][0] * rn * gn[0], y1 = sigmoid_f(bfhi(ow.x)) * nacc[v4][1] * rn * gn[1];
                 const float y2 = sigmoid_f(bflo(ow.y)) * nacc[v4][2] * rn * gn[2], y3 = sigmoid_f(bfhi(ow.y)) * nacc[v4][3] * rn * gn[3];
                 *(u32x2*)(Y + (rowbase + irow) * 1024 + h * 128 + v) = (u32x2){pk2(y0, y1), pk2(y2, y3)};
             }
+            load_o(c + 1 < 64 ? c + 1 : 63);
             m_prev = mnew;
         }
     }
@@ -606,14 +652,14 @@
     typedef short v4i16_t __attribute__((ext_vector_type(4)));
     return __builtin_bit_cast(s16x4, __builtin_amdgcn_ds_read_tr16_b64_v4i16((LASQ v4i16_t*)(p)));
 }
-__device__ __forceinline__ void attn_phase(const Args& a, unsigned char* lds, int tid, int lane, int wave) {
+__device__ __forceinline__ void attn_phase(const DArgs& a, unsigned char* lds, int tid, int lane, int wave) {
     bf16_t* QKV = (bf16_t*)(a.ws + OFF_R);
     float* lse = (float*)(a.ws + OFF_LSE);
     unsigned char* Kl = lds;
     unsigned char* Vl = lds + 34816;
     const int fr = lane & 15, fq = lane >> 4;
-    const int NU = 8 * 3 * 8 * 32, GS = gridDim.x;
-    int ui = blockIdx.x;
+    const int NU = 8 * 3 * 8 * 32, GS = a.nbk;
+    int ui = a.bid;
     if (ui >= NU) return;
     AttnUnit U = attn_decode(ui);
     int st = U.hasprev ? 0 : 1;
@@ -718,11 +764,11 @@
         first = firstn; U = Un; st = stn;
     }
 }
-__device__ __forceinline__ void attn_merge_phase(const Args& a, int half, int lane, int wave) {
+__device__ __forceinline__ void attn_merge_phase(const DArgs& a, int half, int lane, int wave) {
     const bf16_t* QKV = (const bf16_t*)(a.ws + OFF_R);
     const float* lse = (const float*)(a.ws + OFF_LSE);
     bf16_t* Y = (bf16_t*)(a.ws + OFF_Y) + (size_t)half * 32768 * 1024;
-    const int gw = blockIdx.x * 8 + wave, NGW = gridDim.x * 8;
+    const int gw = a.bid * 8 + wave, NGW = a.nbk * 8;
     const int hh = lane >> 3, d0 = (lane & 7) * 16;
     for (int rl = gw; rl < 32768; rl += NGW) {
         float ls[3], mx = -1e30f;
@@ -749,8 +795,77 @@
     }
 }
 
-template <class Epi> __device__ __forceinline__ void run_gemm(unsigned char* lds, const bf16_t* A, const bf16_t* Bt, int M, int N, int K, const Epi& E) {
-    pg8::Gemm g{A, Bt, M, N, K}; pg8::StaticOrder S; S.init(M, N, (int)gridDim.x, (int)blockIdx.x);
+#define LAS __attribute__((address_space(3)))
+#define XB_TMO      128
+#define XB_XCNT(j)  (256  + 64 * (j))
+#define XB_XSUB(j)  (1280 + 64 * (j))
+#define XB_XGEN(j)  (2304 + 64 * (j))
+#define XB_TOP      3328
+#define XB_TOPGEN   3392
+#define XCD_BAR_WORDS 3456
+#define XB_SPIN_CAP (1u << 18)
+
+__device__ __forceinline__ unsigned xb_ld(unsigned* p)              { return __hip_atomic_load(p, __ATOMIC_RELAXED, __HIP_MEMORY_SCOPE_AGENT); }
+__device__ __forceinline__ unsigned xb_add(unsigned* p, unsigned v) { return __hip_atomic_fetch_add(p, v, __ATOMIC_RELAXED, __HIP_MEMORY_SCOPE_AGENT); }
+__device__ __forceinline__ unsigned xb_xcc_id() { return (unsigned)__builtin_amdgcn_s_getreg((3 << 11) | 20) & 0xFu; }
+#define XB_SPIN(cond, bar) do { unsigned _sp = 0; while (cond) { __builtin_amdgcn_s_sleep(1); \
+    if ((++_sp & 255u) == 0u) { if (xb_ld(&(bar)[XB_TMO])) break; if (_sp > XB_SPIN_CAP) { atomicAdd(&(bar)[XB_TMO], 1u); break; } } } } while (0)
+
+struct XcdBarrier {
+    unsigned* bar; unsigned x;
+    volatile LAS unsigned* st;
+};
+
+__device__ __forceinline__ XcdBarrier xcd_barrier_post(unsigned* bar, volatile LAS unsigned* st) {
+    XcdBarrier b; b.bar = bar; b.x = xb_xcc_id(); b.st = st;
+    if (threadIdx.x == 0) (void)xb_add(&bar[XB_XCNT(b.x)], 1u);
+    return b;
+}
+__device__ __forceinline__ void xcd_barrier_complete(unsigned* bar, unsigned x, unsigned& nloc, unsigned& nx) {
+    const unsigned G = gridDim.x * gridDim.y * gridDim.z;
+    unsigned sum, cnt, mine, sp = 0u;
+    for (;;) {
+        sum = 0u; cnt = 0u; mine = 0u;
+#pragma unroll
+        for (unsigned j = 0; j < 16; ++j) { const unsigned c = xb_ld(&bar[XB_XCNT(j)]); sum += c; cnt += (c > 0u) ? 1u : 0u; mine = (j == x) ? c : mine; }
+        if (sum == G) break;
+        __builtin_amdgcn_s_sleep(1);
+        if ((++sp & 255u) == 0u) { if (xb_ld(&bar[XB_TMO])) break; if (sp > XB_SPIN_CAP) { atomicAdd(&bar[XB_TMO], 1u); break; } }
+    }
+    nloc = mine > 0u ? mine : 1u; nx = cnt > 0u ? cnt : 1u;
+}
+
+__device__ __forceinline__ void xcd_barrier(const XcdBarrier& b) {
+    asm volatile("s_waitcnt vmcnt(0)" ::: "memory");
+    __syncthreads();
+    if (threadIdx.x == 0) {
+        unsigned* bar = b.bar;
+        __builtin_amdgcn_s_waitcnt(0);
+        unsigned nloc = b.st[0], nx = b.st[1];
+        if (nloc == 0u) { xcd_barrier_complete(bar, b.x, nloc, nx); b.st[0] = nloc; b.st[1] = nx; }
+        const unsigned old = xb_add(&bar[XB_XSUB(b.x)], 1u);
+        const unsigned gen = old / nloc;
+        if (old + 1u == (gen + 1u) * nloc) {
+            __builtin_amdgcn_fence(__ATOMIC_RELEASE, "agent");
+            asm volatile("s_waitcnt vmcnt(0)" ::: "memory");
+            const unsigned og = xb_add(&bar[XB_TOP], 1u);
+            const unsigned tg = og / nx;
+            if (og + 1u == (tg + 1u) * nx) xb_add(&bar[XB_TOPGEN], 1u);
+            else XB_SPIN(xb_ld(&bar[XB_TOPGEN]) == tg, bar);
+            __builtin_amdgcn_fence(__ATOMIC_ACQUIRE, "agent");
+            xb_add(&bar[XB_XGEN(b.x)], 1u);
+            asm volatile("s_waitcnt vmcnt(0)" ::: "memory");
+        } else {
+            XB_SPIN(xb_ld(&bar[XB_XGEN(b.x)]) == gen, bar);
+            __builtin_amdgcn_fence(__ATOMIC_ACQUIRE, "agent");
+            asm volatile("s_waitcnt vmcnt(0)" ::: "memory");
+        }
+    }
+    __syncthreads();
+}
+
+template <class Epi> __device__ __forceinline__ void run_gemm(unsigned char* lds, const bf16_t* A, const bf16_t* Bt, int M, int N, int K, const Epi& E, int bid, int nbk) {
+    pg8::Gemm g{A, Bt, M, N, K}; pg8::StaticOrder S; S.init(M, N, nbk, bid);
     pg8::gemm_phase<Epi, pg8::StaticOrder, true, true>((PG8_LAS unsigned char*)lds, g, S, E);
 }
 #ifndef RPT
@@ -800,9 +915,14 @@
     typedef __attribute__((address_space(4))) const Args* KArgsPtr;
     KArgsPtr ap = (KArgsPtr)__builtin_amdgcn_kernarg_segment_ptr();
     const int ph_lo = ap->ph_lo;
+    volatile LAS unsigned* bst = (volatile LAS unsigned*)(LAS unsigned char*)(lds + LDS_BYTES - 16);
+    if (threadIdx.x < 4) bst[threadIdx.x] = 0u;
+    __syncthreads();
+    const XcdBarrier xbar = xcd_barrier_post((unsigned*)ap->ws, bst);
     for (int ph = ph_lo; ; ++ph) {
         asm volatile("" : "+s"(ap));
-        Args a;
+        DArgs a;
+        { int b_ = blockIdx.x, n_ = gridDim.x; asm volatile("" : "+s"(b_), "+s"(n_)); a.bid = b_; a.nbk = n_; }
 #pragma unroll
         for (int i = 0; i < 15; ++i) a.in[i] = ap->in[i];
         a.out = ap->out; a.ws = ap->ws; a.ph_lo = ap->ph_lo; a.ph_hi = ap->ph_hi;
@@ -829,33 +949,33 @@
         if (type == PT_P0 && (EN >> PT_P0 & 1)) {
             p0_phase(a, lds, tid, lane, wave);
         } else if (type == PT_LNMOD && (EN >> PT_LNMOD & 1)) {
-            lnmod_phase(vin, has_ln, pg, pb, modl, s, H, stats, lane, wave);
+            lnmod_phase(vin, has_ln, pg, pb, modl, s, H, stats, lane, wave, a.bid, a.nbk);
         } else if (type == PT_G1 && (EN >> PT_G1 & 1)) {
             EpiSwiGLU E{R};
-            run_gemm(lds, H, (const bf16_t*)(ws + OFF_W1) + (size_t)(l * 2 + x) * 5632 * 1024, T, 5632, 1024, E);
+            run_gemm(lds, H, (const bf16_t*)(ws + OFF_W1) + (size_t)(l * 2 + x) * 5632 * 1024, T, 5632, 1024, E, a.bid, a.nbk);
         } else if (type == PT_RES && (EN >> PT_RES & 1)) {
             const bf16_t* A; const bf16_t* Bt; int K; float wgt;
             if (s == 1) { A = Yb; Bt = (const bf16_t*)(ws + (l == 0 ? OFF_WMO : OFF_WAO)); K = 1024; wgt = 1.0f; }
             else { A = R; Bt = (const bf16_t*)(ws + OFF_W2) + (size_t)(l * 2 + (s >> 1)) * 1024 * 2816; K = 2816; wgt = 0.5f; }
             EpiResidual E{vin, v, stats, pg, pb, modl + (s * 3 + 2) * DM, wgt, has_ln};
-            run_gemm(lds, A, Bt, T, 1024, K, E);
+            run_gemm(lds, A, Bt, T, 1024, K, E, a.bid, a.nbk);
         } else if (type == PT_MPROJ && (EN >> PT_MPROJ & 1)) {
             EpiStoreBf16 E{R, 3328};
-            run_gemm(lds, H, (const bf16_t*)(ws + OFF_WM), T, 3328, 1024, E);
+            run_gemm(lds, H, (const bf16_t*)(ws + OFF_WM), T, 3328, 1024, E, a.bid, a.nbk);
         } else if (type == PT_MCELL && (EN >> PT_MCELL & 1)) {
             mlstm_phase(a, lds, tid, lane, wave);
         } else if (type == PT_QKV && (EN >> PT_QKV & 1)) {
             EpiStoreBf16 E{R, 9216};
-            run_gemm(lds, H + (size_t)x * 32768 * 1024, (const bf16_t*)(ws + OFF_WA), 32768, 9216, 1024, E);
+            run_gemm(lds, H + (size_t)x * 32768 * 1024, (const bf16_t*)(ws + OFF_WA), 32768, 9216, 1024, E, a.bid, a.nbk);
         } else if (type == PT_ATT && (EN >> PT_ATT & 1)) {
             attn_phase(a, lds, tid, lane, wave);
         } else if (type == PT_MERGE && (EN >> PT_MERGE & 1)) {
             attn_merge_phase(a, x, lane, wave);
         } else {
-            final_ln_phase(v, lng + 5 * DM, lnb + 5 * DM, lane, wave);
+            final_ln_phase(v, lng + 5 * DM, lnb + 5 * DM, lane, wave, a.bid, a.nbk);
         }
         asm volatile("" : "+s"(ap));
-        if (ph + 1 < ap->ph_hi) grid.sync();
+        if (ph + 1 < ap->ph_hi) { if (ph == ph_lo) grid.sync(); else xcd_barrier(xbar); }
     }
 #endif
 }
@@ -877,17 +997,10 @@
         grid = cus * 1;
     }
     if (grid < 0) return;
+    if (hipMemsetAsync(d_ws, 0, 16384, stream) != hipSuccess) { fprintf(stderr, "kernel_launch: memset of the barrier words failed\n"); return; }
     Args a{};
     for (int i = 0; i < 15; ++i) a.in[i] = (const float*)d_in[i];
     a.out = (float*)d_out; a.ws = (unsigned char*)d_ws;
-#if MK_SPLIT
-    for (int ph = 0; ph < N_PHASES; ++ph) {
-        a.ph_lo = ph; a.ph_hi = ph + 1;
-        void* args[] = {&a};
-        hipError_t e = hipLaunchCooperativeKernel((const void*)fwd_kernel, dim3(grid), dim3(512), args, LDS_BYTES, stream);
-        if (e != hipSuccess) { fprintf(stderr, "kernel_launch: cooperative launch failed: %s\n", hipGetErrorString(e)); break; }
-    }
-#else
     a.ph_lo = 0; a.ph_hi = N_PHASES;
 #if RPT
     { const int cnt[10] = {1, 6, 4, 6, 1, 1, 2, 2, 2, 1}; for (int t = 0; t < 10; ++t) if ((RPT >> t) & 1) a.ph_hi += cnt[t]; }
@@ -895,5 +1008,4 @@
     void* args[] = {&a};
     hipError_t e = hipLaunchCooperativeKernel((const void*)fwd_kernel, dim3(grid), dim3(512), args, LDS_BYTES, stream);
     if (e != hipSuccess) fprintf(stderr, "kernel_launch: cooperative launch failed: %s (grid %d)\n", hipGetErrorString(e), grid);
-#endif
-}
+}
```

Result: faster. 8.200 ms (-6.7%).
